# Performance work log

Hardware: AMD Instinct MI355X
Metric: run time of the kernel (lower is better)

## Reference

```python
"""One inference step of a 4-layer chunk-causal hybrid streaming encoder trunk.

Layer i uses token mixer (i mod 2): even layers = multi-head latent attention (MLA,
DeepSeek-V3 style, low-rank q and kv compression plus a decoupled shared rotary key),
odd layers = multi-scale causal pooling mixer (PoolFormer style, windows 2/4/8/16 over
four channel groups). Every layer is followed by a gated ConvFFN (causal depthwise
conv, width 3, between up-projection and SiLU gate). Sandwich RMSNorm around every
sub-layer; the post-norm output is added to the residual.

Inputs:
  x_prompt    (BATCH, SEQ, D_MODEL)            first SEQ frames of BATCH new streams
  x_sample    (DEC_BATCH, DEC_SEQ, D_MODEL)    next frames of DEC_BATCH running streams
  cache_ckv   (N_MLA_LAYERS, DEC_BATCH, PAST_LEN, KV_LORA)   normalised kv latents
  cache_krope (N_MLA_LAYERS, DEC_BATCH, PAST_LEN, D_ROPE)    rotated shared keys
  state_pool  (N_POOL_LAYERS, DEC_BATCH, POOL_HIST, D_MODEL) last 15 normed pooler inputs
  state_conv  (DEPTH, DEC_BATCH, CONV_WIDTH-1, 2*D_FF)       last 2 up-projected FFN rows
  followed by the weights.
Outputs (tuple):
  y_prompt     (BATCH, SEQ, D_MODEL)
  y_sample     (DEC_BATCH, DEC_SEQ, D_MODEL)
  new_ckv_p    (N_MLA_LAYERS, BATCH, SEQ, KV_LORA)
  new_krope_p  (N_MLA_LAYERS, BATCH, SEQ, D_ROPE)
  new_pool_p   (N_POOL_LAYERS, BATCH, POOL_HIST, D_MODEL)
  new_conv_p   (DEPTH, BATCH, CONV_WIDTH-1, 2*D_FF)
  new_ckv_s    (N_MLA_LAYERS, DEC_BATCH, DEC_SEQ, KV_LORA)
  new_krope_s  (N_MLA_LAYERS, DEC_BATCH, DEC_SEQ, D_ROPE)
  new_pool_s   (N_POOL_LAYERS, DEC_BATCH, POOL_HIST, D_MODEL)
  new_conv_s   (DEPTH, DEC_BATCH, CONV_WIDTH-1, 2*D_FF)
"""
import jax, jax.numpy as jnp
from jax import lax

D_MODEL = 2048
BATCH = 8
SEQ = 4096
DEPTH = 4
DEC_BATCH = 32
DEC_SEQ = 16
PAST_LEN = 2048

CHUNK = 64
Q_BLOCK = 128
N_HEADS = 16
Q_LORA = 512
KV_LORA = 512
D_NOPE = 128
D_ROPE = 64
D_V = 128
ROPE_BASE = 10000.0
ATTN_SCALE = (D_NOPE + D_ROPE) ** -0.5
POOL_WINDOWS = (2, 4, 8, 16)
N_POOL_GROUPS = len(POOL_WINDOWS)
POOL_GROUP_DIM = D_MODEL // N_POOL_GROUPS
POOL_HIST = max(POOL_WINDOWS) - 1
D_FF = 5632
CONV_WIDTH = 3
N_MLA_LAYERS = (DEPTH + 1) // 2
N_POOL_LAYERS = DEPTH // 2
EPS = 1e-6


def rms_norm(x, g):
    xf = x.astype(jnp.float32)
    y = xf * lax.rsqrt(jnp.mean(xf * xf, axis=-1, keepdims=True) + EPS)
    return (y * g.astype(jnp.float32)).astype(x.dtype)


def rope(x, pos):
    half = D_ROPE // 2
    inv = ROPE_BASE ** (-jnp.arange(half, dtype=jnp.float32) / half)
    ang = pos[:, None] * inv[None, :]
    shape = (1, pos.shape[0]) + (1,) * (x.ndim - 3) + (half,)
    c = jnp.cos(ang).reshape(shape)
    s = jnp.sin(ang).reshape(shape)
    xf = x.astype(jnp.float32)
    x1, x2 = xf[..., :half], xf[..., half:]
    return jnp.concatenate([x1 * c - x2 * s, x1 * s + x2 * c], axis=-1).astype(x.dtype)


def chunk_mask(qpos, kpos):
    return (kpos // CHUNK)[None, :] <= (qpos // CHUNK)[:, None]


def masked_softmax(s, mask):
    s = s.astype(jnp.float32) * ATTN_SCALE
    s = jnp.where(mask[None, None], s, -jnp.inf)
    return jax.nn.softmax(s, axis=-1)


def mla_project(h, pos, w_dq, q_norm, w_uq, w_dkv, kv_norm):
    B, S, _ = h.shape
    cq = rms_norm(h @ w_dq, q_norm)
    q = (cq @ w_uq).reshape(B, S, N_HEADS, D_NOPE + D_ROPE)
    q_nope = q[..., :D_NOPE]
    q_rope = rope(q[..., D_NOPE:], pos)
    kv = h @ w_dkv
    ckv = rms_norm(kv[..., :KV_LORA], kv_norm)
    kr = rope(kv[..., KV_LORA:], pos)
    return q_nope, q_rope, ckv, kr


def mla_prompt(h, w_dq, q_norm, w_uq, w_dkv, kv_norm, w_uk, w_uv, w_o):
    B, S, _ = h.shape
    pos_i = jnp.arange(S, dtype=jnp.int32)
    q_nope, q_rope, ckv, kr = mla_project(h, pos_i.astype(jnp.float32), w_dq, q_norm, w_uq, w_dkv, kv_norm)
    k_nope = jnp.einsum('bkc,chd->bkhd', ckv, w_uk)
    v = jnp.einsum('bkc,chd->bkhd', ckv, w_uv)
    outs = []
    for j in range(S // Q_BLOCK):
        q0, q1 = j * Q_BLOCK, (j + 1) * Q_BLOCK
        s = (jnp.einsum('bqhd,bkhd->bhqk', q_nope[:, q0:q1], k_nope[:, :q1])
             + jnp.einsum('bqhr,bkr->bhqk', q_rope[:, q0:q1], kr[:, :q1]))
        p = masked_softmax(s, chunk_mask(pos_i[q0:q1], pos_i[:q1])).astype(v.dtype)
        outs.append(jnp.einsum('bhqk,bkhd->bqhd', p, v[:, :q1]))
    o = jnp.concatenate(outs, axis=1).reshape(B, S, N_HEADS * D_V)
    return o @ w_o, ckv, kr


def mla_sample(h, cache_ckv, cache_kr, w_dq, q_norm, w_uq, w_dkv, kv_norm, w_uk, w_uv, w_o):
    B, S, _ = h.shape
    P = cache_ckv.shape[1]
    qpos = P + jnp.arange(S, dtype=jnp.int32)
    kpos = jnp.arange(P + S, dtype=jnp.int32)
    q_nope, q_rope, ckv, kr = mla_project(h, qpos.astype(jnp.float32), w_dq, q_norm, w_uq, w_dkv, kv_norm)
    ckv_all = jnp.concatenate([cache_ckv, ckv], axis=1)
    kr_all = jnp.concatenate([cache_kr, kr], axis=1)
    q_lat = jnp.einsum('bqhd,chd->bqhc', q_nope, w_uk)
    s = (jnp.einsum('bqhc,bkc->bhqk', q_lat, ckv_all)
         + jnp.einsum('bqhr,bkr->bhqk', q_rope, kr_all))
    p = masked_softmax(s, chunk_mask(qpos, kpos)).astype(ckv_all.dtype)
    o_lat = jnp.einsum('bhqk,bkc->bqhc', p, ckv_all)
    o = jnp.einsum('bqhc,chd->bqhd', o_lat, w_uv).reshape(B, S, N_HEADS * D_V)
    return o @ w_o, ckv, kr


def pool_mix(h, hist, pos0, w_pool, scale):
    B, S, D = h.shape
    Hh = hist.shape[1]
    xcat = jnp.concatenate([hist, h], axis=1)
    T = Hh + S
    pos = (pos0 - Hh) + jnp.arange(T, dtype=jnp.float32)
    xg = xcat.astype(jnp.float32).reshape(B, T, N_POOL_GROUPS, POOL_GROUP_DIM)
    cs = jnp.cumsum(xg, axis=1)
    means = []
    for g, w in enumerate(POOL_WINDOWS):
        csg = cs[:, :, g]
        lag = jnp.pad(csg, ((0, 0), (w, 0), (0, 0)))[:, :T]
        cnt = jnp.minimum(jnp.float32(w), pos + 1.0)
        means.append(((csg - lag) / cnt[None, :, None])[:, Hh:])
    mean = jnp.stack(means, axis=2)
    d = (mean - xg[:, Hh:]).astype(h.dtype)
    y = jnp.einsum('bsgc,gcd->bsgd', d, w_pool).reshape(B, S, D) * scale
    return y, xcat[:, T - POOL_HIST:]


def conv_ffn(h, hist, w_up, conv_w, conv_b, w_down):
    S = h.shape[1]
    up = h @ w_up
    upad = jnp.concatenate([hist, up], axis=1)
    c = conv_b
    for k in range(CONV_WIDTH):
        c = c + conv_w[k] * upad[:, k:k + S]
    gate, val = c[..., :D_FF], c[..., D_FF:]
    out = (jax.nn.silu(gate) * val) @ w_down
    return out, upad[:, upad.shape[1] - (CONV_WIDTH - 1):]


def setup_inputs(seed: int = 0) -> dict:
    key = jax.random.key(seed)
    ks = jax.random.split(key, 21)
    f32 = jnp.float32

    def nrm(k, shape, scale=1.0):
        return jax.random.normal(k, shape, f32) * scale

    NM, NP = N_MLA_LAYERS, N_POOL_LAYERS
    return {
        "x_prompt": nrm(ks[0], (BATCH, SEQ, D_MODEL)),
        "x_sample": nrm(ks[1], (DEC_BATCH, DEC_SEQ, D_MODEL)),
        "cache_ckv": nrm(ks[2], (NM, DEC_BATCH, PAST_LEN, KV_LORA)),
        "cache_krope": nrm(ks[3], (NM, DEC_BATCH, PAST_LEN, D_ROPE)),
        "state_pool": nrm(ks[4], (NP, DEC_BATCH, POOL_HIST, D_MODEL)),
        "state_conv": nrm(ks[5], (DEPTH, DEC_BATCH, CONV_WIDTH - 1, 2 * D_FF)),
        "norm_g": 1.0 + nrm(ks[6], (DEPTH, 4, D_MODEL), 0.05),
        "mla_w_dq": nrm(ks[7], (NM, D_MODEL, Q_LORA), D_MODEL ** -0.5),
        "mla_q_norm": 1.0 + nrm(ks[8], (NM, Q_LORA), 0.05),
        "mla_w_uq": nrm(ks[9], (NM, Q_LORA, N_HEADS * (D_NOPE + D_ROPE)), Q_LORA ** -0.5),
        "mla_w_dkv": nrm(ks[10], (NM, D_MODEL, KV_LORA + D_ROPE), D_MODEL ** -0.5),
        "mla_kv_norm": 1.0 + nrm(ks[11], (NM, KV_LORA), 0.05),
        "mla_w_uk": nrm(ks[12], (NM, KV_LORA, N_HEADS, D_NOPE), KV_LORA ** -0.5),
        "mla_w_uv": nrm(ks[13], (NM, KV_LORA, N_HEADS, D_V), KV_LORA ** -0.5),
        "mla_w_o": nrm(ks[14], (NM, N_HEADS * D_V, D_MODEL), (N_HEADS * D_V) ** -0.5),
        "pool_w": nrm(ks[15], (NP, N_POOL_GROUPS, POOL_GROUP_DIM, POOL_GROUP_DIM), POOL_GROUP_DIM ** -0.5),
        "pool_scale": 1.0 + nrm(ks[16], (NP, D_MODEL), 0.1),
        "ffn_w_up": nrm(ks[17], (DEPTH, D_MODEL, 2 * D_FF), D_MODEL ** -0.5),
        "ffn_conv_w": nrm(ks[18], (DEPTH, CONV_WIDTH, 2 * D_FF), CONV_WIDTH ** -0.5),
        "ffn_conv_b": nrm(ks[19], (DEPTH, 2 * D_FF), 0.01),
        "ffn_w_down": nrm(ks[20], (DEPTH, D_FF, D_MODEL), D_FF ** -0.5),
    }


def reference(x_prompt, x_sample, cache_ckv, cache_krope, state_pool, state_conv, norm_g,
              mla_w_dq, mla_q_norm, mla_w_uq, mla_w_dkv, mla_kv_norm, mla_w_uk, mla_w_uv, mla_w_o,
              pool_w, pool_scale, ffn_w_up, ffn_conv_w, ffn_conv_b, ffn_w_down):
    xp, xs = x_prompt, x_sample
    B = xp.shape[0]
    ckv_p, kr_p, ckv_s, kr_s = [], [], [], []
    pool_p, pool_s, conv_p, conv_s = [], [], [], []
    for i in range(DEPTH):
        g = norm_g[i]
        hp = rms_norm(xp, g[0])
        hs = rms_norm(xs, g[0])
        j = i // 2
        if i % 2 == 0:
            w = (mla_w_dq[j], mla_q_norm[j], mla_w_uq[j], mla_w_dkv[j], mla_kv_norm[j],
                 mla_w_uk[j], mla_w_uv[j], mla_w_o[j])
            mp, c_p, r_p = mla_prompt(hp, *w)
            ms, c_s, r_s = mla_sample(hs, cache_ckv[j], cache_krope[j], *w)
            ckv_p.append(c_p); kr_p.append(r_p); ckv_s.append(c_s); kr_s.append(r_s)
        else:
            mp, st_p = pool_mix(hp, hp[:, :0], 0, pool_w[j], pool_scale[j])
            ms, st_s = pool_mix(hs, state_pool[j], PAST_LEN, pool_w[j], pool_scale[j])
            pool_p.append(st_p); pool_s.append(st_s)
        xp = xp + rms_norm(mp, g[1])
        xs = xs + rms_norm(ms, g[1])
        hp = rms_norm(xp, g[2])
        hs = rms_norm(xs, g[2])
        zero_hist = jnp.zeros((B, CONV_WIDTH - 1, 2 * D_FF), hp.dtype)
        fp, cv_p = conv_ffn(hp, zero_hist, ffn_w_up[i], ffn_conv_w[i], ffn_conv_b[i], ffn_w_down[i])
        fs, cv_s = conv_ffn(hs, state_conv[i], ffn_w_up[i], ffn_conv_w[i], ffn_conv_b[i], ffn_w_down[i])
        conv_p.append(cv_p); conv_s.append(cv_s)
        xp = xp + rms_norm(fp, g[3])
        xs = xs + rms_norm(fs, g[3])
    return (xp, xs,
            jnp.stack(ckv_p), jnp.stack(kr_p), jnp.stack(pool_p), jnp.stack(conv_p),
            jnp.stack(ckv_s), jnp.stack(kr_s), jnp.stack(pool_s), jnp.stack(conv_s))
```

## Files before the change

kernel.hip:

```cpp
#define DBL_MASK 0u
#ifndef MK_PER_PHASE
#define MK_PER_PHASE 0
#endif
#include <hip/hip_runtime.h>
#include <cstdio>
#include <cstdint>
namespace pg8 {
#define PG8_LAS __attribute__((address_space(3)))
#define PG8_GAS __attribute__((address_space(1)))
typedef unsigned short bf16_t;
typedef short bf16x8 __attribute__((ext_vector_type(8)));
typedef float f32x4 __attribute__((ext_vector_type(4)));
typedef unsigned u32x4 __attribute__((ext_vector_type(4)));
typedef unsigned u32x2 __attribute__((ext_vector_type(2)));
constexpr int BM = 256, BK = 64, HALF = 128, HTB = HALF * BK * 2  , STAGE_BYTES = 8 * HTB, NXCD = 8, WGM = 8;

__host__ __device__ __forceinline__ int lds_byte(int r, int c) { const int st = (r >> 4) * 2 + (c >> 5), rr = r & 15, cc = c & 31, ob = rr * 64 + cc * 2; return st * 1024 + (ob ^ (((ob >> 9) & 1) << 5)); }
__host__ __device__ __forceinline__ void stage_rc(int b, int& R, int& C) { const int st = b / 1024, sb = b % 1024, swz = sb ^ (((sb >> 9) & 1) << 5); R = (st >> 1) * 16 + swz / 64; C = (st & 1) * 32 + (swz % 64) / 2; }
__host__ __device__ __forceinline__ int perm32(int rho) { const int n = rho >> 4, i = rho & 15; return 8 * (i >> 2) + 4 * n + (i & 3); }

struct Unit { int pm, pn; };

struct OrderBase {
    int nM, nN, nwg, G, c;
    __device__ __forceinline__ void init(int nM_, int nN_, int G_, int c_) { nM = nM_; nN = nN_; nwg = nM * nN; G = G_; c = c_; }
    __device__ __forceinline__ bool next(int i, Unit& u) const {
        const long L = (long)i * G + c; if (L >= nwg) return false;
        int wgid = (int)L; { const int q = nwg / NXCD, r = nwg % NXCD, xcd = wgid % NXCD, off = wgid / NXCD; wgid = (xcd < r ? xcd * (q + 1) : r * (q + 1) + (xcd - r) * q) + off; }
        const int nig = WGM * nN, gid = wgid / nig, fm = gid * WGM, gsz = (nM - fm) < WGM ? (nM - fm) : WGM;
        u.pm = fm + ((wgid % nig) % gsz); u.pn = (wgid % nig) / gsz; return true;
    }
    __device__ __forceinline__ void a_ready(const Unit&) const {}
    __device__ __forceinline__ void done(const Unit&) const {}
};
struct SchedPlain : OrderBase {
    const char* A; const char* B; int lda, ldb, K;
    __device__ __forceinline__ const char* a_ptr(const Unit& u) const { return A + (size_t)u.pm * 256 * lda * 2; }
    __device__ __forceinline__ const char* b_ptr(const Unit& u) const { return B + (size_t)u.pn * 256 * ldb * 2; }
};
struct SchedBatch : OrderBase {
    const char* A; const char* B; int lda, ldb, K; size_t b_pm;
    __device__ __forceinline__ const char* a_ptr(const Unit& u) const { return A + (size_t)u.pm * 256 * lda * 2; }
    __device__ __forceinline__ const char* b_ptr(const Unit& u) const { return B + (size_t)u.pm * b_pm + (size_t)u.pn * 256 * ldb * 2; }
};
struct SchedQlat : OrderBase {
    const char* A; const char* B; int lda, ldb, K;
    __device__ __forceinline__ const char* a_ptr(const Unit& u) const { return A + ((size_t)(u.pm & 1) * 256 * lda + (size_t)(u.pm >> 1) * 192) * 2; }
    __device__ __forceinline__ const char* b_ptr(const Unit& u) const { return B + ((size_t)(u.pm >> 1) * 512 + (size_t)u.pn * 256) * ldb * 2; }
};
struct SchedOV : OrderBase {
    const char* A; const char* B; int lda, ldb, K;
    __device__ __forceinline__ const char* a_ptr(const Unit& u) const { return A + (size_t)u.pm * 256 * lda * 2; }
    __device__ __forceinline__ const char* b_ptr(const Unit& u) const { return B + (size_t)(u.pm >> 2) * 256 * ldb * 2; }
};
struct SchedPool : OrderBase {
    const char* A; const char* B; int lda, ldb, K;
    __device__ __forceinline__ const char* a_ptr(const Unit& u) const { return A + ((size_t)u.pm * 256 * lda + (size_t)(u.pn >> 1) * 512) * 2; }
    __device__ __forceinline__ const char* b_ptr(const Unit& u) const { return B + (size_t)u.pn * 256 * ldb * 2; }
};

struct SchedSplit : OrderBase {
    const char* A; const char* B; int lda, ldb, K;
    __device__ __forceinline__ const char* a_ptr(const Unit& u) const { return A + ((size_t)(u.pm & 1) * 256 * lda + (size_t)(u.pm >> 1) * K) * 2; }
    __device__ __forceinline__ const char* b_ptr(const Unit& u) const { return B + ((size_t)u.pn * 256 * ldb + (size_t)(u.pm >> 1) * K) * 2; }
};

__device__ __forceinline__ unsigned cvt_pk_bf16(float lo, float hi) { unsigned r; asm volatile("v_cvt_pk_bf16_f32 %0, %1, %2" : "=v"(r) : "v"(lo), "v"(hi)); return r; }

struct EpiF32 {
    static constexpr bool PERM = false, APERM = false, AFTER_DRAIN = false;
    float* C; int ldc;
    __device__ __forceinline__ void operator()(const f32x4 (&acc)[2][2][4][2], const Unit& u, int wr, int wc, int fr, int fq) const {
        const int row0 = u.pm * BM + wr * 64 + fr, col0 = u.pn * BM + wc * 32 + 4 * fq;
#pragma unroll
        for (int ai = 0; ai < 2; ++ai)
#pragma unroll
            for (int m = 0; m < 4; ++m) { float* rowp = C + (size_t)(row0 + ai * HALF + m * 16) * ldc + col0;
#pragma unroll
                for (int bj = 0; bj < 2; ++bj)
#pragma unroll
                    for (int n = 0; n < 2; ++n) *(PG8_GAS f32x4*)(rowp + bj * HALF + n * 16) = acc[ai][bj][m][n]; }
    }
};
struct EpiSlab {
    static constexpr bool PERM = false, APERM = false, AFTER_DRAIN = false;
    float* C;
    __device__ __forceinline__ void operator()(const f32x4 (&acc)[2][2][4][2], const Unit& u, int wr, int wc, int fr, int fq) const {
        float* base = C + ((size_t)(u.pm >> 1) * 512 + (u.pm & 1) * 256 + wr * 64 + fr) * 2048 + u.pn * BM + wc * 32 + 4 * fq;
#pragma unroll
        for (int ai = 0; ai < 2; ++ai)
#pragma unroll
            for (int m = 0; m < 4; ++m) { float* rowp = base + (size_t)(ai * HALF + m * 16) * 2048;
#pragma unroll
                for (int bj = 0; bj < 2; ++bj)
#pragma unroll
                    for (int n = 0; n < 2; ++n) *(PG8_GAS f32x4*)(rowp + bj * HALF + n * 16) = acc[ai][bj][m][n]; }
    }
};
template <int MODE> struct EpiB {
    static constexpr bool PERM = true, APERM = false, AFTER_DRAIN = false;
    bf16_t* O; int ldc; const float* scale;
    __device__ __forceinline__ void operator()(const f32x4 (&acc)[2][2][4][2], const Unit& u, int wr, int wc, int fr, int fq) const {
        f32x4 sv[2][2];
        if (MODE == 0) {
#pragma unroll
            for (int bj = 0; bj < 2; ++bj)
#pragma unroll
                for (int n = 0; n < 2; ++n) sv[bj][n] = scale ? *(const PG8_GAS f32x4*)(scale + u.pn * BM + bj * HALF + wc * 32 + 8 * fq + 4 * n) : (f32x4){1.f, 1.f, 1.f, 1.f};
        }
#pragma unroll
        for (int ai = 0; ai < 2; ++ai)
#pragma unroll
            for (int m = 0; m < 4; ++m) {
                const int r = ai * HALF + wr * 64 + m * 16 + fr;
#pragma unroll
                for (int bj = 0; bj < 2; ++bj) {
                    const int c = bj * HALF + wc * 32 + 8 * fq;
                    bf16_t* p;
                    if (MODE == 0) p = O + (size_t)(u.pm * BM + r) * ldc + u.pn * BM + c;
                    else if (MODE == 1) { const int tok = 256 * (u.pm & 1) + r; p = O + (size_t)((tok >> 4) * 256 + (u.pm >> 1) * 16 + (tok & 15)) * 640 + u.pn * BM + c; }
                    else if (MODE == 2) { p = O + (size_t)((r >> 4) * 512 + 16 * u.pm + (r & 15)) * 512 + u.pn * BM + c; }
                    else { const int tok = 256 * (u.pm & 1) + r; p = O + (size_t)(32768 + tok) * 2048 + (u.pm >> 1) * 128 + (c & 127); }
                    if (MODE == 3 && bj != ((u.pm >> 1) & 1)) continue;
                    f32x4 v0 = acc[ai][bj][m][0], v1 = acc[ai][bj][m][1];
                    if (MODE == 0) { v0 = v0 * sv[bj][0]; v1 = v1 * sv[bj][1]; }
                    u32x4 w; w.x = cvt_pk_bf16(v0[0], v0[1]); w.y = cvt_pk_bf16(v0[2], v0[3]); w.z = cvt_pk_bf16(v1[0], v1[1]); w.w = cvt_pk_bf16(v1[2], v1[3]);
                    *(PG8_GAS u32x4*)p = w;
                }
            }
    }
};
struct EpiKV {
    static constexpr bool PERM = true, APERM = false, AFTER_DRAIN = false;
    bf16_t* K2; bf16_t* V2;
    __device__ __forceinline__ void operator()(const f32x4 (&acc)[2][2][4][2], const Unit& u, int wr, int wc, int fr, int fq) const {
#pragma unroll
        for (int ai = 0; ai < 2; ++ai)
#pragma unroll
            for (int m = 0; m < 4; ++m) {
                const size_t t = (size_t)u.pm * BM + ai * HALF + wr * 64 + m * 16 + fr;
#pragma unroll
                for (int bj = 0; bj < 2; ++bj) {
                    const int d = wc * 32 + 8 * fq;
                    bf16_t* p = u.pn < 8 ? K2 + t * 3072 + (2 * u.pn + bj) * 192 + d : V2 + t * 2048 + (u.pn - 8) * BM + bj * HALF + d;
                    const f32x4 v0 = acc[ai][bj][m][0], v1 = acc[ai][bj][m][1];
                    u32x4 w; w.x = cvt_pk_bf16(v0[0], v0[1]); w.y = cvt_pk_bf16(v0[2], v0[3]); w.z = cvt_pk_bf16(v1[0], v1[1]); w.w = cvt_pk_bf16(v1[2], v1[3]);
                    *(PG8_GAS u32x4*)p = w;
                }
            }
    }
};
struct EpiQRope {
    static constexpr bool PERM = true, APERM = false, AFTER_DRAIN = false;
    bf16_t* O; const float* ctab; const float* stab;
    __device__ __forceinline__ void operator()(const f32x4 (&acc)[2][2][4][2], const Unit& u, int wr, int wc, int fr, int fq) const {
#pragma unroll
        for (int bj = 0; bj < 2; ++bj) {
            const int c = u.pn * BM + bj * HALF + wc * 32 + 8 * fq;
            const int k32 = (u.pn * 8 + bj * 4 + wc) % 6;
            const bool rope = k32 >= 4;
            const int i0 = ((k32 - 4) * 32 + 8 * fq) >> 1;
#pragma unroll
            for (int ai = 0; ai < 2; ++ai)
#pragma unroll
                for (int m = 0; m < 4; ++m) {
                    const int t = u.pm * BM + ai * HALF + wr * 64 + m * 16 + fr;
                    f32x4 v0 = acc[ai][bj][m][0], v1 = acc[ai][bj][m][1];
                    if (rope) {
                        const int pos = t < 32768 ? (t & 4095) : 2048 + ((t - 32768) & 15);
                        const f32x4 cs = *(const PG8_GAS f32x4*)(ctab + pos * 32 + i0), sn = *(const PG8_GAS f32x4*)(stab + pos * 32 + i0);
                        const float a0 = v0[0], b0 = v0[1], a1 = v0[2], b1 = v0[3], a2 = v1[0], b2 = v1[1], a3 = v1[2], b3 = v1[3];
                        v0[0] = a0 * cs[0] - b0 * sn[0]; v0[1] = a0 * sn[0] + b0 * cs[0];
                        v0[2] = a1 * cs[1] - b1 * sn[1]; v0[3] = a1 * sn[1] + b1 * cs[1];
                        v1[0] = a2 * cs[2] - b2 * sn[2]; v1[1] = a2 * sn[2] + b2 * cs[2];
                        v1[2] = a3 * cs[3] - b3 * sn[3]; v1[3] = a3 * sn[3] + b3 * cs[3];
                    }
                    u32x4 w; w.x = cvt_pk_bf16(v0[0], v0[1]); w.y = cvt_pk_bf16(v0[2], v0[3]); w.z = cvt_pk_bf16(v1[0], v1[1]); w.w = cvt_pk_bf16(v1[2], v1[3]);
                    *(PG8_GAS u32x4*)(O + (size_t)t * 3072 + c) = w;
                }
        }
    }
};
template <int CTRL> __device__ __forceinline__ float dppf(float x) { return __builtin_bit_cast(float, __builtin_amdgcn_update_dpp(0, __builtin_bit_cast(int, x), CTRL, 0xf, 0xf, false)); }
__device__ __forceinline__ f32x4 ror1(f32x4 x) { return (f32x4){dppf<0x121>(x[0]), dppf<0x121>(x[1]), dppf<0x121>(x[2]), dppf<0x121>(x[3])}; }
__device__ __forceinline__ f32x4 ror2(f32x4 x) { return (f32x4){dppf<0x122>(x[0]), dppf<0x122>(x[1]), dppf<0x122>(x[2]), dppf<0x122>(x[3])}; }
__device__ __forceinline__ f32x4 sel4(bool c, f32x4 a, f32x4 b) { return (f32x4){c ? a[0] : b[0], c ? a[1] : b[1], c ? a[2] : b[2], c ? a[3] : b[3]}; }
__device__ __forceinline__ float silu_mul(float g, float v) { const float e = __builtin_amdgcn_exp2f(g * -1.4426950408889634f); return g * __builtin_amdgcn_rcpf(1.0f + e) * v; }
template <int CTRL> __device__ __forceinline__ float dpp_old(float old, float x) { return __builtin_bit_cast(float, __builtin_amdgcn_update_dpp(__builtin_bit_cast(int, old), __builtin_bit_cast(int, x), CTRL, 0xf, 0xf, false)); }
__device__ __forceinline__ f32x4 shr1_old(f32x4 old, f32x4 x) { return (f32x4){dpp_old<0x111>(old[0], x[0]), dpp_old<0x111>(old[1], x[1]), dpp_old<0x111>(old[2], x[2]), dpp_old<0x111>(old[3], x[3])}; }
struct EpiUp {
    static constexpr bool PERM = true, APERM = true, AFTER_DRAIN = false;
    bf16_t* act; bf16_t* bnd_first; bf16_t* bnd_last; const float* cw; const float* cb; const float* hist; float* oconv_p; float* oconv_s; const float* rs;
    __device__ __forceinline__ void operator()(const f32x4 (&acc)[2][2][4][2], const Unit& u, int wr, int wc, int fr, int fq) const {
        const bool sample = u.pm >= 128;
        const int colh = wc * 32 + 8 * fq, jg = u.pn * 128 + colh, np = u.pn * 256 + colh;
        u32x2 stash[2][4];
        const f32x4 zero4 = (f32x4){0.f, 0.f, 0.f, 0.f};
#pragma unroll
        for (int n = 0; n < 2; ++n) {
            const int jc = jg + 4 * n;
            const f32x4 w0g = *(const PG8_GAS f32x4*)(cw + jc), w1g = *(const PG8_GAS f32x4*)(cw + 11264 + jc), w2g = *(const PG8_GAS f32x4*)(cw + 2 * 11264 + jc), bg = *(const PG8_GAS f32x4*)(cb + jc);
            const f32x4 w0v = *(const PG8_GAS f32x4*)(cw + 5632 + jc), w1v = *(const PG8_GAS f32x4*)(cw + 11264 + 5632 + jc), w2v = *(const PG8_GAS f32x4*)(cw + 2 * 11264 + 5632 + jc), bv = *(const PG8_GAS f32x4*)(cb + 5632 + jc);
#pragma unroll
            for (int ai = 0; ai < 2; ++ai) {
                const int strip = u.pm * 4 + ai * 2 + wr;
                const f32x4 r4 = *(const PG8_GAS f32x4*)(rs + u.pm * BM + ai * HALF + wr * 64 + 4 * fr);
                const f32x4 xg0 = acc[ai][0][0][n] * r4[0], xg1 = acc[ai][0][1][n] * r4[1], xg2 = acc[ai][0][2][n] * r4[2], xg3 = acc[ai][0][3][n] * r4[3];
                const f32x4 xv0 = acc[ai][1][0][n] * r4[0], xv1 = acc[ai][1][1][n] * r4[1], xv2 = acc[ai][1][2][n] * r4[2], xv3 = acc[ai][1][3][n] * r4[3];
                f32x4 pg3 = shr1_old(zero4, xg3), pg2 = shr1_old(zero4, xg2), pv3 = shr1_old(zero4, xv3), pv2 = shr1_old(zero4, xv2);
                if (sample) {
                    const int sb = (u.pm - 128) * 16 + ai * 8 + wr * 4 + (fr >> 2);
                    if ((fr & 3) == 0) { const float* hp = hist + (size_t)sb * 2 * 11264 + jc;
                        pg2 = *(const PG8_GAS f32x4*)(hp); pg3 = *(const PG8_GAS f32x4*)(hp + 11264); pv2 = *(const PG8_GAS f32x4*)(hp + 5632); pv3 = *(const PG8_GAS f32x4*)(hp + 11264 + 5632); }
                    if ((fr & 3) == 3) { float* op = oconv_s + (size_t)(sb * 2) * 11264 + jc; *(PG8_GAS f32x4*)op = xg2; *(PG8_GAS f32x4*)(op + 5632) = xv2; *(PG8_GAS f32x4*)(op + 11264) = xg3; *(PG8_GAS f32x4*)(op + 11264 + 5632) = xv3; }
                } else {
                    if (fr == 0) { bf16_t* bp = bnd_first + (size_t)(strip * 2) * 11264 + np + 4 * n;
                        u32x2 a; a.x = cvt_pk_bf16(xg0[0], xg0[1]); a.y = cvt_pk_bf16(xg0[2], xg0[3]); *(PG8_GAS u32x2*)bp = a;
                        u32x2 b; b.x = cvt_pk_bf16(xv0[0], xv0[1]); b.y = cvt_pk_bf16(xv0[2], xv0[3]); *(PG8_GAS u32x2*)(bp + 128) = b;
                        u32x2 c; c.x = cvt_pk_bf16(xg1[0], xg1[1]); c.y = cvt_pk_bf16(xg1[2], xg1[3]); *(PG8_GAS u32x2*)(bp + 11264) = c;
                        u32x2 d; d.x = cvt_pk_bf16(xv1[0], xv1[1]); d.y = cvt_pk_bf16(xv1[2], xv1[3]); *(PG8_GAS u32x2*)(bp + 11264 + 128) = d; }
                    if (fr == 15) { bf16_t* bp = bnd_last + (size_t)(strip * 2) * 11264 + np + 4 * n;
                        u32x2 a; a.x = cvt_pk_bf16(xg2[0], xg2[1]); a.y = cvt_pk_bf16(xg2[2], xg2[3]); *(PG8_GAS u32x2*)bp = a;
                        u32x2 b; b.x = cvt_pk_bf16(xv2[0], xv2[1]); b.y = cvt_pk_bf16(xv2[2], xv2[3]); *(PG8_GAS u32x2*)(bp + 128) = b;
                        u32x2 c; c.x = cvt_pk_bf16(xg3[0], xg3[1]); c.y = cvt_pk_bf16(xg3[2], xg3[3]); *(PG8_GAS u32x2*)(bp + 11264) = c;
                        u32x2 d; d.x = cvt_pk_bf16(xv3[0], xv3[1]); d.y = cvt_pk_bf16(xv3[2], xv3[3]); *(PG8_GAS u32x2*)(bp + 11264 + 128) = d;
                        if ((strip & 63) == 63) { float* op = oconv_p + (size_t)((strip >> 6) * 2) * 11264 + jc; *(PG8_GAS f32x4*)op = xg2; *(PG8_GAS f32x4*)(op + 5632) = xv2; *(PG8_GAS f32x4*)(op + 11264) = xg3; *(PG8_GAS f32x4*)(op + 11264 + 5632) = xv3; } }
                }
                const f32x4 cg0 = bg + w0g * pg2 + w1g * pg3 + w2g * xg0, cv0 = bv + w0v * pv2 + w1v * pv3 + w2v * xv0;
                const f32x4 cg1 = bg + w0g * pg3 + w1g * xg0 + w2g * xg1, cv1 = bv + w0v * pv3 + w1v * xv0 + w2v * xv1;
                const f32x4 cg2 = bg + w0g * xg0 + w1g * xg1 + w2g * xg2, cv2 = bv + w0v * xv0 + w1v * xv1 + w2v * xv2;
                const f32x4 cg3 = bg + w0g * xg1 + w1g * xg2 + w2g * xg3, cv3 = bv + w0v * xv1 + w1v * xv2 + w2v * xv3;
                const f32x4 cgs[4] = {cg0, cg1, cg2, cg3}, cvs[4] = {cv0, cv1, cv2, cv3};
#pragma unroll
                for (int m = 0; m < 4; ++m) {
                    u32x2 pk; pk.x = cvt_pk_bf16(silu_mul(cgs[m][0], cvs[m][0]), silu_mul(cgs[m][1], cvs[m][1])); pk.y = cvt_pk_bf16(silu_mul(cgs[m][2], cvs[m][2]), silu_mul(cgs[m][3], cvs[m][3]));
                    if (n == 0) stash[ai][m] = pk;
                    else if (sample || m >= 2 || fr != 0) { const int t = u.pm * BM + ai * HALF + wr * 64 + 4 * fr + m;
                        u32x4 w; w.x = stash[ai][m].x; w.y = stash[ai][m].y; w.z = pk.x; w.w = pk.y; *(PG8_GAS u32x4*)(act + (size_t)t * 5632 + jg) = w; }
                }
            }
        }
    }
};

template <class Epi, class Sched, bool ALIGN_EPI = true>
__device__ __forceinline__ void gemm_phase(PG8_LAS unsigned char* lds, const Sched& S, const Epi& E) {
    int tid_ = threadIdx.x; asm volatile("" : "+v"(tid_));
    const int tid = tid_, wid = __builtin_amdgcn_readfirstlane(tid >> 6), lane = tid & 63, wr = wid >> 2, wc = wid & 3, fr = lane & 15, fq = lane >> 4;
    const int K = S.K, nt = K / BK, lda = S.lda, ldb = S.ldb;
    unsigned voffA[2], voffB[2];
#pragma unroll
    for (int i = 0; i < 2; ++i) { int R, C; stage_rc(tid * 16 + i * 8192, R, C); const int Rb = Epi::PERM ? ((R & ~31) + perm32(R & 31)) : R;
        const int Ra = Epi::APERM ? ((R & ~63) + 4 * (R & 15) + ((R >> 4) & 3)) : R;
        voffA[i] = (unsigned)(Ra * lda + C) * 2u; voffB[i] = (unsigned)(Rb * ldb + C) * 2u; }
    const size_t kstep = (size_t)(BK * 2);
    const size_t hA = (size_t)HALF * lda * 2, hB = (size_t)HALF * ldb * 2;
    const unsigned ldsw = (unsigned)wid * 1024u;
    const int aoff = lds_byte(wr * 64 + fr, fq * 8), boff = lds_byte(wc * 32 + fr, fq * 8);
#define PG8_SA(b, h) (((b) * 2 + (h)) * HTB)
#define PG8_SB(b, h) ((4 + (b) * 2 + (h)) * HTB)
#define PG8_STAGE(bufoff, gbase, voff) do { _Pragma("unroll") for (int _i = 0; _i < 2; ++_i) \
        __builtin_amdgcn_global_load_lds((const unsigned*)((const char*)(gbase) + (voff)[_i]), (PG8_LAS unsigned*)(lds + (bufoff) + ldsw + _i * 8192), 16, 0, 0); } while (0)
#define PG8_LDA(dst, b, h) do { _Pragma("unroll") for (int m = 0; m < 4; ++m) _Pragma("unroll") for (int k = 0; k < 2; ++k) dst[m][k] = *(const PG8_LAS bf16x8*)(lds + PG8_SA(b, h) + aoff + m * 2048 + k * 1024); } while (0)
#define PG8_LDB(dst, b, h) do { _Pragma("unroll") for (int n = 0; n < 2; ++n) _Pragma("unroll") for (int k = 0; k < 2; ++k) dst[n][k] = *(const PG8_LAS bf16x8*)(lds + PG8_SB(b, h) + boff + n * 2048 + k * 1024); } while (0)
#define PG8_MMA(ai, bj, At, Bt) do { __builtin_amdgcn_s_setprio(1); _Pragma("unroll") for (int m = 0; m < 4; ++m) _Pragma("unroll") for (int n = 0; n < 2; ++n) _Pragma("unroll") for (int k = 0; k < 2; ++k) \
        acc[ai][bj][m][n] = __builtin_amdgcn_mfma_f32_16x16x32_bf16(Bt[n][k], At[m][k], acc[ai][bj][m][n], 0, 0, 0); __builtin_amdgcn_s_setprio(0); } while (0)
#define PG8_WAIT_V(n) asm volatile("s_waitcnt vmcnt(" #n ")" ::: "memory")
#define PG8_WAIT_L(n) asm volatile("s_waitcnt lgkmcnt(" #n ")" ::: "memory")
#define PG8_BAR __builtin_amdgcn_s_barrier()
#define PG8_SCHED __builtin_amdgcn_sched_barrier(0)
    Unit cur, nxt; int ui = 0;
    if (!S.next(0, cur)) return;
    f32x4 acc[2][2][4][2];
#pragma unroll
    for (int a = 0; a < 2; ++a)
#pragma unroll
        for (int b = 0; b < 2; ++b)
#pragma unroll
            for (int m = 0; m < 4; ++m)
#pragma unroll
                for (int n = 0; n < 2; ++n) acc[a][b][m][n] = (f32x4){0.f, 0.f, 0.f, 0.f};
    bf16x8 At[4][2], B0[2][2], B1[2][2];
    const char* cA = S.a_ptr(cur); const char* cB = S.b_ptr(cur);
    S.a_ready(cur);
    PG8_STAGE(PG8_SB(0, 0), cB, voffB); PG8_STAGE(PG8_SB(0, 1), cB + hB, voffB); PG8_STAGE(PG8_SA(0, 0), cA, voffA); PG8_STAGE(PG8_SA(0, 1), cA + hA, voffA);
    if (wr == 1) PG8_BAR;
    PG8_WAIT_V(2); PG8_BAR;
    PG8_STAGE(PG8_SB(1, 0), cB + kstep, voffB); PG8_STAGE(PG8_SA(1, 0), cA + kstep, voffA); PG8_STAGE(PG8_SB(1, 1), cB + hB + kstep, voffB);
    PG8_WAIT_V(6); PG8_BAR;
    for (;;) {
        const bool has_next = S.next(ui + 1, nxt);
        const char* nA = has_next ? S.a_ptr(nxt) : cA; const char* nB = has_next ? S.b_ptr(nxt) : cB;
        for (int t = 0; t < nt; t += 2) {
            const bool last = (t == nt - 2);
            const char* a1 = cA + (size_t)(t + 1) * kstep;
            const char* a2 = last ? nA : cA + (size_t)(t + 2) * kstep; const char* b2 = last ? nB : cB + (size_t)(t + 2) * kstep;
            const char* a3 = a2 + kstep; const char* b3 = b2 + kstep;
            if (last && has_next) S.a_ready(nxt);
            PG8_LDB(B0, 0, 0); PG8_LDB(B1, 0, 1); PG8_SCHED; PG8_LDA(At, 0, 0); PG8_STAGE(PG8_SA(1, 1), a1 + hA, voffA);
            PG8_WAIT_V(8); PG8_WAIT_L(0); PG8_BAR; PG8_MMA(0, 0, At, B0); PG8_MMA(0, 1, At, B1); PG8_BAR; PG8_SCHED;
            PG8_LDA(At, 0, 1); PG8_STAGE(PG8_SB(0, 0), b2, voffB); PG8_STAGE(PG8_SB(0, 1), b2 + hB, voffB); PG8_STAGE(PG8_SA(0, 0), a2, voffA);
            PG8_WAIT_V(8); PG8_WAIT_L(0); PG8_BAR; PG8_MMA(1, 0, At, B0); PG8_MMA(1, 1, At, B1); PG8_BAR; PG8_SCHED;
            PG8_LDB(B0, 1, 0); PG8_LDB(B1, 1, 1); PG8_SCHED; PG8_LDA(At, 1, 0); PG8_STAGE(PG8_SA(0, 1), a2 + hA, voffA);
            PG8_WAIT_V(8); PG8_WAIT_L(0); PG8_BAR; PG8_MMA(0, 0, At, B0); PG8_MMA(0, 1, At, B1); PG8_BAR; PG8_SCHED;
            PG8_LDA(At, 1, 1); PG8_STAGE(PG8_SB(1, 0), b3, voffB); PG8_STAGE(PG8_SB(1, 1), b3 + hB, voffB); PG8_STAGE(PG8_SA(1, 0), a3, voffA);
            PG8_WAIT_V(8); PG8_WAIT_L(0); PG8_BAR; PG8_MMA(1, 0, At, B0); PG8_MMA(1, 1, At, B1); PG8_BAR; PG8_SCHED;
        }
        if constexpr (ALIGN_EPI) { if (wr == 0) PG8_BAR; }
        E(acc, cur, wr, wc, fr, fq); S.done(cur);
        if (!has_next) break;
#pragma unroll
        for (int a = 0; a < 2; ++a)
#pragma unroll
            for (int b = 0; b < 2; ++b)
#pragma unroll
                for (int m = 0; m < 4; ++m)
#pragma unroll
                    for (int n = 0; n < 2; ++n) acc[a][b][m][n] = (f32x4){0.f, 0.f, 0.f, 0.f};
        cur = nxt; cA = nA; cB = nB; ++ui;
        if constexpr (ALIGN_EPI) { if (wr == 1) PG8_BAR; }
    }
    PG8_WAIT_V(0);
    if constexpr (!ALIGN_EPI) { if (wr == 0) PG8_BAR; }
    PG8_BAR;
#undef PG8_SA
#undef PG8_SB
#undef PG8_STAGE
#undef PG8_LDA
#undef PG8_LDB
#undef PG8_MMA
#undef PG8_WAIT_V
#undef PG8_WAIT_L
#undef PG8_BAR
#undef PG8_SCHED
}
}
namespace att {
#define ATT_LAS __attribute__((address_space(3)))
typedef unsigned short bf16;
using bf16x8 = __attribute__((ext_vector_type(8))) short;
using s16x4  = __attribute__((ext_vector_type(4))) short;
using f32x16 = __attribute__((ext_vector_type(16))) float;
using u32x4  = __attribute__((ext_vector_type(4))) unsigned;
constexpr int NW = 8, QBLK = 32, KVBLK = 64;
constexpr float SCALE = 0.07216878364870322f;
constexpr float THR = 8.f;
constexpr int LDQ = 3072, LDK = 3072, LDV = 2048, LDO = 2048;
constexpr int SHM_V = KVBLK * 128 * 2, SHM_K = KVBLK * 192 * 2, OFF_K = 0, OFF_V = 2 * SHM_K, OFF_WS = OFF_V + 3 * SHM_V, SHM_ATTN = OFF_WS + NW * 64 * 4;
#define KSWZ(row, colB) ((row) * 384 + ((colB) ^ (((row) & 7) << 4)))
#define SBAR() __builtin_amdgcn_sched_barrier(0)
__device__ __forceinline__ int crow(int r, int hi) { return (r & 3) + 8 * (r >> 2) + 4 * hi; }
__device__ __forceinline__ unsigned cvtpk(float lo, float hi) { unsigned r; asm volatile("v_cvt_pk_bf16_f32 %0, %1, %2" : "=v"(r) : "v"(lo), "v"(hi)); return r; }
__device__ __forceinline__ __amdgpu_buffer_rsrc_t mk_rsrc(const void* p) {
  const unsigned long a = (unsigned long)p; const unsigned lo = __builtin_amdgcn_readfirstlane((unsigned)a), hi = __builtin_amdgcn_readfirstlane((unsigned)(a >> 32));
  return __builtin_amdgcn_make_buffer_rsrc((void*)(((unsigned long)hi << 32) | lo), (short)0, 0x7fffffff, 0x00020000);
}
__device__ __forceinline__ bf16x8 ld8(const bf16* p) { return *(const __attribute__((address_space(1))) bf16x8*)p; }

__device__ __forceinline__ void partialSM(f32x16& p0, f32x16& p1, float& m_reg, float& mn, float& alpha, bool dead) {
  constexpr float C = SCALE * 1.4426950408889634f;
  if (dead) {
#pragma unroll
    for (int r = 0; r < 16; ++r) { p0[r] = -__builtin_inff(); p1[r] = -__builtin_inff(); }
  }
  float pmax = p0[0];
#pragma unroll
  for (int r = 1; r < 16; ++r) pmax = fmaxf(pmax, p0[r]);
#pragma unroll
  for (int r = 0; r < 16; ++r) pmax = fmaxf(pmax, p1[r]);
  { auto rr = __builtin_amdgcn_permlane32_swap(__float_as_uint(pmax), __float_as_uint(pmax), false, false);
    pmax = fmaxf(__uint_as_float(rr[0]), __uint_as_float(rr[1])); }
  if (__builtin_expect(__all(pmax - m_reg <= THR / SCALE), 1)) { mn = m_reg; alpha = 1.f; }
  else { mn = fmaxf(m_reg, pmax); alpha = __builtin_amdgcn_exp2f((m_reg - mn) * C); m_reg = mn; }
  float mnC = -mn * C;
#pragma unroll
  for (int r = 0; r < 16; ++r) p0[r] = fmaf(p0[r], C, mnC);
#pragma unroll
  for (int r = 0; r < 16; ++r) p1[r] = fmaf(p1[r], C, mnC);
#pragma unroll
  for (int r = 0; r < 16; ++r) p0[r] = __builtin_amdgcn_exp2f(p0[r]);
}
__device__ __forceinline__ void finishSM(f32x16& p0, f32x16& p1, float alpha, float& l_reg, bf16x8& pa0, bf16x8& pa1, bf16x8& pa2, bf16x8& pa3) {
#pragma unroll
  for (int r = 0; r < 16; ++r) p1[r] = __builtin_amdgcn_exp2f(p1[r]);
  float ps = 0;
#pragma unroll
  for (int r = 0; r < 16; ++r) ps += p0[r];
#pragma unroll
  for (int r = 0; r < 16; ++r) ps += p1[r];
  { auto rr = __builtin_amdgcn_permlane32_swap(__float_as_uint(ps), __float_as_uint(ps), false, false);
    ps = __uint_as_float(rr[0]) + __uint_as_float(rr[1]); }
  l_reg = l_reg * alpha + ps;
#define PK4(P, BASE, OUT) do { unsigned a0 = cvtpk(P[BASE + 0], P[BASE + 1]), a1 = cvtpk(P[BASE + 2], P[BASE + 3]);   \
    unsigned b0 = cvtpk(P[BASE + 4], P[BASE + 5]), b1 = cvtpk(P[BASE + 6], P[BASE + 7]);                              \
    auto r0 = __builtin_amdgcn_permlane32_swap(a0, b0, false, false); auto r1 = __builtin_amdgcn_permlane32_swap(a1, b1, false, false); \
    u32x4 w = {r0[0], r1[0], r0[1], r1[1]}; OUT = *reinterpret_cast<bf16x8*>(&w); } while (0)
  PK4(p0, 0, pa0); PK4(p0, 8, pa1); PK4(p1, 0, pa2); PK4(p1, 8, pa3);
#undef PK4
}
__device__ __forceinline__ void qkt(f32x16& p0, f32x16& p1, const ATT_LAS char* Ks, const bf16x8* qr, int r32, int hi) {
  p0 = f32x16{}; p1 = f32x16{};
  bf16x8 ka = *reinterpret_cast<const ATT_LAS bf16x8*>(Ks + KSWZ(r32, hi * 16)), kb = *reinterpret_cast<const ATT_LAS bf16x8*>(Ks + KSWZ(32 + r32, hi * 16));
#pragma unroll
  for (int d0 = 0; d0 < 12; ++d0) {
    bf16x8 na = ka, nb = kb;
    if (d0 < 11) { const int cb = ((d0 + 1) * 16 + hi * 8) * 2;
      na = *reinterpret_cast<const ATT_LAS bf16x8*>(Ks + KSWZ(r32, cb)); nb = *reinterpret_cast<const ATT_LAS bf16x8*>(Ks + KSWZ(32 + r32, cb)); }
    p0 = __builtin_amdgcn_mfma_f32_32x32x16_bf16(ka, qr[d0], p0, 0, 0, 0);
    p1 = __builtin_amdgcn_mfma_f32_32x32x16_bf16(kb, qr[d0], p1, 0, 0, 0);
    ka = na; kb = nb; }
}
__device__ __forceinline__ int v_st(int k, int c) { const int kk = (k & ~0xC) | ((k & 4) << 1) | ((k & 8) >> 1); return ((kk >> 3) * 4 + (c >> 5)) * 512 + ((kk & 7) * 32 + (c & 31)) * 2; }
__device__ __forceinline__ int v_rd_base(int lane) { return ((lane & 3) << 3) | (((lane >> 2) & 3) << 6) | (((lane >> 4) & 1) << 5) | (((lane >> 5) & 1) << 8); }
constexpr int v_rd_off(int d0, int ks, int half) { return d0 * 512 + ks * 4096 + half * 2048; }
template <int OFF> __device__ __forceinline__ s16x4 tr_read(int vb) {
  s16x4 r; asm volatile("ds_read_b64_tr_b16 %0, %1 offset:%2" : "=&v"(r) : "v"(vb), "i"(OFF) : "memory"); return r;
}
template <int D0> __device__ __forceinline__ void pv_one(f32x16& od, int vb, bf16x8 pa0, bf16x8 pa1, bf16x8 pa2, bf16x8 pa3) {
  const s16x4 l0 = tr_read<v_rd_off(D0, 0, 0)>(vb), h0 = tr_read<v_rd_off(D0, 0, 1)>(vb), l1 = tr_read<v_rd_off(D0, 1, 0)>(vb), h1 = tr_read<v_rd_off(D0, 1, 1)>(vb);
  const s16x4 l2 = tr_read<v_rd_off(D0, 2, 0)>(vb), h2 = tr_read<v_rd_off(D0, 2, 1)>(vb), l3 = tr_read<v_rd_off(D0, 3, 0)>(vb), h3 = tr_read<v_rd_off(D0, 3, 1)>(vb);
  asm volatile("s_waitcnt lgkmcnt(0)" ::: "memory"); SBAR();
#define PK(L, H) (bf16x8){L[0], L[1], L[2], L[3], H[0], H[1], H[2], H[3]}
  od = __builtin_amdgcn_mfma_f32_32x32x16_bf16(pa0, PK(l0, h0), od, 0, 0, 0);
  od = __builtin_amdgcn_mfma_f32_32x32x16_bf16(pa1, PK(l1, h1), od, 0, 0, 0);
  od = __builtin_amdgcn_mfma_f32_32x32x16_bf16(pa2, PK(l2, h2), od, 0, 0, 0);
  od = __builtin_amdgcn_mfma_f32_32x32x16_bf16(pa3, PK(l3, h3), od, 0, 0, 0);
#undef PK
}
__device__ __forceinline__ void pv_d0(f32x16* o, int vb, bf16x8 pa0, bf16x8 pa1, bf16x8 pa2, bf16x8 pa3) {
  pv_one<0>(o[0], vb, pa0, pa1, pa2, pa3); pv_one<1>(o[1], vb, pa0, pa1, pa2, pa3); pv_one<2>(o[2], vb, pa0, pa1, pa2, pa3); pv_one<3>(o[3], vb, pa0, pa1, pa2, pa3);
}

__device__ __forceinline__ void attn_unit(const bf16* __restrict__ Qb, const bf16* __restrict__ Kh, const bf16* __restrict__ Vh,
                                          bf16* __restrict__ Ob, int NT, int qb, ATT_LAS char* lds) {
  int tid_ = threadIdx.x; asm volatile("" : "+v"(tid_));
  const int tid = tid_, wid = __builtin_amdgcn_readfirstlane(tid >> 6), lane = tid & 63, r32 = lane & 31, hi = lane >> 5;
  const int lim = 4 * qb + (wid >> 1);
  ATT_LAS char* K_lds = lds + OFF_K; ATT_LAS char* V_lds = lds + OFF_V;
  ATT_LAS float* ws = (ATT_LAS float*)(lds + OFF_WS) + wid * 64; ATT_LAS float* li_l = ws; ATT_LAS float* al_l = ws + 32;
  unsigned ko[3], vo[2];
#pragma unroll
  for (int i = 0; i < 3; ++i) { const int s = i * 512 + tid, row = s / 24, cs = s - row * 24, c = (cs & ~7) | ((cs ^ row) & 7); ko[i] = (unsigned)(row * (LDK * 2) + c * 16); }
#pragma unroll
  for (int i = 0; i < 2; ++i) { const int B = (i * 512 + tid) * 16, sub = B >> 9, within = B & 511, kk = (sub >> 2) * 8 + (within >> 6), k = (kk & ~0xC) | ((kk & 4) << 1) | ((kk & 8) >> 1), col = (sub & 3) * 32 + ((within & 63) >> 1);
    vo[i] = (unsigned)(k * (LDV * 2) + col * 2); }
  const int ldsw = wid * 1024;
#define DMA(t, vs) do { const char* kt_ = (const char*)Kh + (size_t)(t) * (KVBLK * LDK * 2); const char* vt_ = (const char*)Vh + (size_t)(t) * (KVBLK * LDV * 2); \
    ATT_LAS char* kd_ = K_lds + ((t) & 1) * SHM_K + ldsw; ATT_LAS char* vd_ = V_lds + (vs) * SHM_V + ldsw; \
    _Pragma("unroll") for (int i_ = 0; i_ < 3; ++i_) __builtin_amdgcn_global_load_lds((const __attribute__((address_space(1))) unsigned*)(kt_ + ko[i_]), (ATT_LAS unsigned*)(kd_ + i_ * 8192), 16, 0, 0); \
    _Pragma("unroll") for (int i_ = 0; i_ < 2; ++i_) __builtin_amdgcn_global_load_lds((const __attribute__((address_space(1))) unsigned*)(vt_ + vo[i_]), (ATT_LAS unsigned*)(vd_ + i_ * 8192), 16, 0, 0); } while (0)
#define WAITBAR() do { asm volatile("s_waitcnt vmcnt(0)" ::: "memory"); __builtin_amdgcn_s_barrier(); asm volatile("" ::: "memory"); } while (0)
#define RESC(a) do { if (__any((a) < 1.f)) { if (hi == 0) al_l[r32] = (a); asm volatile("s_waitcnt lgkmcnt(0)" ::: "memory"); \
    _Pragma("unroll") for (int d = 0; d < 4; ++d) _Pragma("unroll") for (int r = 0; r < 16; ++r) o[d][r] *= al_l[crow(r, hi)]; } } while (0)
  DMA(0, 0);
  float m_reg = -1e30f, l_reg = 0; f32x16 o[4] = {}; bf16x8 qr[12];
  const bf16* Qw = Qb + (long)(wid * QBLK + r32) * LDQ + hi * 8;
#pragma unroll
  for (int d0 = 0; d0 < 12; ++d0) qr[d0] = ld8(Qw + d0 * 16);
  const int vb0 = (int)(unsigned)(unsigned long)V_lds + v_rd_base(lane);
  f32x16 pA0, pA1, pB0, pB1; float mnA, mnB, alA, alB; bf16x8 pa0, pa1, pa2, pa3;
  WAITBAR();
#pragma unroll
  for (int d0 = 0; d0 < 12; ++d0) asm volatile("" : "+v"(qr[d0]));
  DMA(1, 1);
  qkt(pA0, pA1, K_lds, qr, r32, hi); partialSM(pA0, pA1, m_reg, mnA, alA, false);
  int vsn = 2, vsp = 0;
  for (int j = 1; j + 1 < NT; j += 2) {
    WAITBAR();
    DMA(j + 1, vsn); vsn = vsn == 2 ? 0 : vsn + 1;
    SBAR(); qkt(pB0, pB1, K_lds + SHM_K, qr, r32, hi);
    finishSM(pA0, pA1, alA, l_reg, pa0, pa1, pa2, pa3); SBAR();
    pv_d0(o, vb0 + vsp * SHM_V, pa0, pa1, pa2, pa3); vsp = vsp == 2 ? 0 : vsp + 1; partialSM(pB0, pB1, m_reg, mnB, alB, j > lim);
    RESC(alB);
    WAITBAR();
    DMA(j + 2, vsn); vsn = vsn == 2 ? 0 : vsn + 1;
    SBAR(); qkt(pA0, pA1, K_lds, qr, r32, hi);
    finishSM(pB0, pB1, alB, l_reg, pa0, pa1, pa2, pa3); SBAR();
    pv_d0(o, vb0 + vsp * SHM_V, pa0, pa1, pa2, pa3); vsp = vsp == 2 ? 0 : vsp + 1; partialSM(pA0, pA1, m_reg, mnA, alA, j + 1 > lim);
    RESC(alA);
  }
  WAITBAR();
  SBAR(); qkt(pB0, pB1, K_lds + SHM_K, qr, r32, hi);
  finishSM(pA0, pA1, alA, l_reg, pa0, pa1, pa2, pa3); SBAR();
  pv_d0(o, vb0 + vsp * SHM_V, pa0, pa1, pa2, pa3); vsp = vsp == 2 ? 0 : vsp + 1; partialSM(pB0, pB1, m_reg, mnB, alB, NT - 1 > lim);
  RESC(alB);
  finishSM(pB0, pB1, alB, l_reg, pa0, pa1, pa2, pa3); SBAR();
  pv_d0(o, vb0 + vsp * SHM_V, pa0, pa1, pa2, pa3);
  if (hi == 0) li_l[r32] = l_reg; asm volatile("s_waitcnt lgkmcnt(0)" ::: "memory");
  float rli[16];
#pragma unroll
  for (int r = 0; r < 16; ++r) rli[r] = __builtin_amdgcn_rcpf(li_l[crow(r, hi)]);
  bf16* Ow = Ob + (long)(wid * QBLK) * LDO;
#pragma unroll
  for (int r = 0; r < 16; ++r) { const int orow = crow(r, hi);
#pragma unroll
    for (int d0 = 0; d0 < 4; ++d0) { const float v = o[d0][r] * rli[r]; unsigned u = __float_as_uint(v); u = (u + 0x7fffu + ((u >> 16) & 1u)) >> 16; ((__attribute__((address_space(1))) bf16*)Ow)[(long)orow * LDO + d0 * 32 + r32] = (bf16)u; } }
  asm volatile("s_waitcnt lgkmcnt(0)" ::: "memory"); __builtin_amdgcn_s_barrier(); asm volatile("" ::: "memory");
#undef DMA
#undef WAITBAR
#undef RESC
}
#undef KSWZ
#undef SBAR
}
constexpr int NWAVES = 8;
constexpr int TP = 32768, TS = 512, T = TP + TS, DM = 2048, DFF = 5632, NUP = 2 * DFF, SEQ = 4096;
constexpr float EPS = 1e-6f;
static_assert((2048 + 16 - 1) / 64 == 2048 / 64, "all cache keys and new keys of a sample stream lie in chunks <= the query chunk: the chunk mask is all-true for the sample streams");
constexpr size_t O_Y = 0, O_CKV_P = O_Y + (size_t)T * DM, O_KR_P = O_CKV_P + (size_t)2 * TP * 512, O_POOL_P = O_KR_P + (size_t)2 * TP * 64, O_CONV_P = O_POOL_P + (size_t)2 * 8 * 15 * DM,
                 O_CKV_S = O_CONV_P + (size_t)4 * 8 * 2 * NUP, O_KR_S = O_CKV_S + (size_t)2 * TS * 512, O_POOL_S = O_KR_S + (size_t)2 * TS * 64, O_CONV_S = O_POOL_S + (size_t)2 * 32 * 15 * DM,
                 O_END = O_CONV_S + (size_t)4 * 32 * 2 * NUP;
static_assert(O_END == 112558080, "d_out size");
constexpr size_t MiB = 1u << 20;
constexpr size_t WS_CTL = 0, CTL_ZERO_BYTES = 1 * MiB;
constexpr size_t WS_ROPE = 1 * MiB;
constexpr size_t WS_RS = 2 * MiB;
constexpr size_t WS_W = 3 * MiB;
constexpr size_t W_MLA = 24 * MiB;
constexpr size_t WO_DQKV = 0, WO_UQ = 5 * MiB, WO_UKV = 8 * MiB, WO_UK2 = 12 * MiB, WO_O = 16 * MiB;
constexpr size_t WS_WPOOL = WS_W + 2 * W_MLA;
constexpr size_t WS_WFFN = WS_WPOOL + 4 * MiB, WO_UP = 0, WO_DOWN = 44 * MiB;
constexpr size_t WS_HB = WS_WFFN + 66 * MiB;
constexpr size_t WS_MB = WS_HB + 130 * MiB;
constexpr size_t WS_S = WS_MB, WS_P = WS_MB + 72 * MiB;
constexpr size_t WS_BND = WS_MB + 130 * MiB;
constexpr size_t WS_XB = WS_BND + 44 * MiB;
constexpr size_t WS_SLAB = WS_XB + 130 * MiB;
constexpr size_t WS_BIG = WS_SLAB + 44 * MiB;
constexpr size_t WS_ACT = WS_BIG;
constexpr size_t WS_Q = WS_BIG, WS_CQ = WS_BIG + 196 * MiB, WS_CKVB = WS_BIG + 229 * MiB, WS_KRB = WS_BIG + 261 * MiB, WS_K2 = WS_BIG + 265 * MiB, WS_V2 = WS_K2 + 192 * MiB;
constexpr size_t WS_KALL = WS_K2, WS_VT = WS_K2 + 90 * MiB, WS_QLAT = WS_K2 + 162 * MiB, WS_OL = WS_K2 + 172 * MiB;
constexpr size_t WS_END = WS_V2 + 128 * MiB;
static_assert(WS_HB == 121 * MiB && WS_END == 1184 * MiB, "ws map");
static_assert((size_t)T * 1280 * 4 <= 174 * MiB && (size_t)T * 5632 * 2 <= WS_END - WS_BIG && (size_t)T * 3072 * 2 + 4096 <= 196 * MiB && (size_t)11 * 512 * 2048 * 4 <= 44 * MiB && WS_OL + 8 * MiB <= WS_V2, "ws aliases");
constexpr int CW_BAR = 4096;

#define GAS __attribute__((address_space(1)))
#define LAS __attribute__((address_space(3)))
typedef unsigned short bf16;
typedef unsigned v4u __attribute__((ext_vector_type(4)));
typedef unsigned v2u __attribute__((ext_vector_type(2)));
typedef float f32x4 __attribute__((ext_vector_type(4)));
typedef short bf16x8 __attribute__((ext_vector_type(8)));
#define LDS_WAIT() asm volatile("s_waitcnt lgkmcnt(0)" ::: "memory")
#define VM_WAIT() asm volatile("s_waitcnt vmcnt(0)" ::: "memory")
__device__ __forceinline__ unsigned f2bf(float f) { unsigned u = __builtin_bit_cast(unsigned, f); return (u + 0x7fffu + ((u >> 16) & 1u)) >> 16; }
__device__ __forceinline__ unsigned pk2(float lo, float hi) { return f2bf(lo) | (f2bf(hi) << 16); }
__device__ __forceinline__ float bflo(unsigned w) { return __builtin_bit_cast(float, w << 16); }
__device__ __forceinline__ float bfhi(unsigned w) { return __builtin_bit_cast(float, w & 0xffff0000u); }

#define XB_TMO      128
#define XB_XCNT(j)  (256  + 64 * (j))
#define XB_XSUB(j)  (1280 + 64 * (j))
#define XB_XGEN(j)  (2304 + 64 * (j))
#define XB_TOP      3328
#define XB_TOPGEN   3392
#define XCD_BAR_WORDS 3456
#define XB_SPIN_CAP (1u << 18)
__device__ __forceinline__ unsigned xb_ld(unsigned* p)              { return __hip_atomic_load(p, __ATOMIC_RELAXED, __HIP_MEMORY_SCOPE_AGENT); }
__device__ __forceinline__ unsigned xb_add(unsigned* p, unsigned v) { return __hip_atomic_fetch_add(p, v, __ATOMIC_RELAXED, __HIP_MEMORY_SCOPE_AGENT); }
__device__ __forceinline__ unsigned xb_xcc_id() { return (unsigned)__builtin_amdgcn_s_getreg((3 << 11) | 20) & 0xFu; }
#define XB_SPIN(cond, bar) do { unsigned _sp = 0; while (cond) { __builtin_amdgcn_s_sleep(1); \
    if ((++_sp & 255u) == 0u) { if (xb_ld(&(bar)[XB_TMO])) break; if (_sp > XB_SPIN_CAP) { atomicAdd(&(bar)[XB_TMO], 1u); break; } } } } while (0)
struct XcdBarrier { unsigned* bar; unsigned x; volatile LAS unsigned* st; };
__device__ __forceinline__ XcdBarrier xcd_barrier_post(unsigned* bar, volatile LAS unsigned* st) {
    XcdBarrier b; b.bar = bar; b.x = xb_xcc_id(); b.st = st;
    if (threadIdx.x == 0) (void)xb_add(&bar[XB_XCNT(b.x)], 1u);
    return b;
}
__device__ __forceinline__ void xcd_barrier_complete(unsigned* bar, unsigned x, unsigned& nloc, unsigned& nx) {
    const unsigned G = gridDim.x * gridDim.y * gridDim.z;
    unsigned sum, cnt, mine, sp = 0u;
    for (;;) {
        sum = 0u; cnt = 0u; mine = 0u;
#pragma unroll
        for (unsigned j = 0; j < 16; ++j) { const unsigned c = xb_ld(&bar[XB_XCNT(j)]); sum += c; cnt += (c > 0u) ? 1u : 0u; mine = (j == x) ? c : mine; }
        if (sum == G) break;
        __builtin_amdgcn_s_sleep(1);
        if ((++sp & 255u) == 0u) { if (xb_ld(&bar[XB_TMO])) break; if (sp > XB_SPIN_CAP) { atomicAdd(&bar[XB_TMO], 1u); break; } }
    }
    nloc = mine > 0u ? mine : 1u; nx = cnt > 0u ? cnt : 1u;
}
__device__ __forceinline__ void xcd_barrier(const XcdBarrier& b) {
    asm volatile("s_waitcnt vmcnt(0)" ::: "memory");
    __syncthreads();
    if (threadIdx.x == 0) {
        unsigned* bar = b.bar;
        __builtin_amdgcn_s_waitcnt(0);
        unsigned nloc = b.st[0], nx = b.st[1];
        if (nloc == 0u) { xcd_barrier_complete(bar, b.x, nloc, nx); b.st[0] = nloc; b.st[1] = nx; }
        const unsigned old = xb_add(&bar[XB_XSUB(b.x)], 1u);
        const unsigned gen = old / nloc;
        if (old + 1u == (gen + 1u) * nloc) {
            __builtin_amdgcn_fence(__ATOMIC_RELEASE, "agent");
            asm volatile("s_waitcnt vmcnt(0)" ::: "memory");
            const unsigned og = xb_add(&bar[XB_TOP], 1u);
            const unsigned tg = og / nx;
            if (og + 1u == (tg + 1u) * nx) xb_add(&bar[XB_TOPGEN], 1u);
            else XB_SPIN(xb_ld(&bar[XB_TOPGEN]) == tg, bar);
            __builtin_amdgcn_fence(__ATOMIC_ACQUIRE, "agent");
            xb_add(&bar[XB_XGEN(b.x)], 1u);
            asm volatile("s_waitcnt vmcnt(0)" ::: "memory");
        } else {
            XB_SPIN(xb_ld(&bar[XB_XGEN(b.x)]) == gen, bar);
            __builtin_amdgcn_fence(__ATOMIC_ACQUIRE, "agent");
            asm volatile("s_waitcnt vmcnt(0)" ::: "memory");
        }
    }
    __syncthreads();
}

constexpr int RING_OFF = 0, RING_BYTES = 131072;
constexpr int LDSCTL_OFF = RING_BYTES, MISC_OFF = LDSCTL_OFF + 320;
constexpr int LDS_BYTES = 147456;
static_assert(att::SHM_ATTN <= RING_BYTES, "attention scratch fits the ring");

struct Frame {
    LAS unsigned char* lds;
    int tid, lane, wave;
    int vcu, G;
    float* out; unsigned char* ws;
};
constexpr int PTR_OFF = MISC_OFF + 256;
__device__ __forceinline__ const float* inp(const Frame& F, int i) {
    int off = PTR_OFF + 8 * i; asm volatile("" : "+s"(off));
    const unsigned long long v = *(const LAS unsigned long long*)(F.lds + off);
    const unsigned lo = __builtin_amdgcn_readfirstlane((unsigned)v), hi = __builtin_amdgcn_readfirstlane((unsigned)(v >> 32));
    return (const float*)(((unsigned long long)hi << 32) | lo);
}
__device__ __forceinline__ void frame_lanes(Frame& F) {
    int t = threadIdx.x; asm volatile("" : "+v"(t)); F.tid = t; F.lane = t & 63; F.wave = __builtin_amdgcn_readfirstlane(t >> 6);
    unsigned long long w = (unsigned long long)F.ws, o = (unsigned long long)F.out; unsigned l = (unsigned)(unsigned long long)F.lds; int g = F.G, v = F.vcu;
    asm volatile("" : "+s"(w), "+s"(o), "+s"(l), "+s"(g), "+s"(v));
    F.ws = (unsigned char*)w; F.out = (float*)o; F.lds = (LAS unsigned char*)(unsigned long long)l; F.G = g; F.vcu = v;
}
__device__ __forceinline__ float shx(float v, int o, int lane) { return __builtin_bit_cast(float, __builtin_amdgcn_ds_bpermute((lane ^ o) << 2, __builtin_bit_cast(int, v))); }
__device__ __forceinline__ float wave_sum(float v, int lane) {
#pragma unroll
    for (int o = 1; o < 64; o <<= 1) v += shx(v, o, lane);
    return v;
}
__device__ __forceinline__ float wave_max(float v, int lane) {
#pragma unroll
    for (int o = 1; o < 64; o <<= 1) v = fmaxf(v, shx(v, o, lane));
    return v;
}

__device__ __forceinline__ int dest_row(int map, int row_off, int n) {
    if (map == 1) { return n < DFF ? ((n >> 7) * 256 + (n & 127)) : (((n - DFF) >> 7) * 256 + 128 + ((n - DFF) & 127)); }
    if (map == 2) { const int h = n / 192, d = n - h * 192; if (d < 128) return n; const int i = d - 128; return h * 192 + 128 + (i < 32 ? 2 * i : 2 * (i - 32) + 1); }
    return row_off + n;
}
__device__ __forceinline__ void transpose_item(const float* W, int ldw, bf16* WT, int ldt, int map, int row_off, int kb, int nb, LAS float* scr, int lane, const float* ks = nullptr) {
    const int k0 = 64 * kb, n0 = 32 * nb;
#pragma unroll
    for (int i = 0; i < 8; ++i) { const int kk = 8 * i + (lane >> 3), c4 = (lane & 7) * 4; f32x4 v = *(const GAS f32x4*)(W + (size_t)(k0 + kk) * ldw + n0 + c4);
        if (ks) v = v * ((const GAS float*)ks)[k0 + kk];
        LAS float* d = scr + kk * 33 + c4; d[0] = v.x; d[1] = v.y; d[2] = v.z; d[3] = v.w; }
    LDS_WAIT(); asm volatile("" ::: "memory");
    const int c = lane & 7;
#pragma unroll
    for (int j = 0; j < 4; ++j) { const int n = (lane >> 3) + 8 * j; const LAS float* s = scr + (8 * c) * 33 + n;
        v4u o; o.x = pk2(s[0 * 33], s[1 * 33]); o.y = pk2(s[2 * 33], s[3 * 33]); o.z = pk2(s[4 * 33], s[5 * 33]); o.w = pk2(s[6 * 33], s[7 * 33]);
        *(GAS v4u*)(WT + (size_t)dest_row(map, row_off, n0 + n) * ldt + k0 + 8 * c) = o; }
    LDS_WAIT(); asm volatile("" ::: "memory");
}

__device__ __forceinline__ void p0_prologue(Frame& F) {
    frame_lanes(F);
    LAS float* scr = (LAS float*)(F.lds + RING_OFF + F.wave * 16384);
    const int gw = F.vcu * NWAVES + F.wave, NGW = F.G * NWAVES;
    {
        float* ct = (float*)(F.ws + WS_ROPE); float* st = ct + 4096 * 32;
        for (int idx = (F.vcu * NWAVES + F.wave) * 64 + F.lane; idx < 4096 * 32; idx += NGW * 64) {
            const int pos = idx >> 5, i = idx & 31;
            double inv = 1.0; for (int k = 0; k < i; ++k) inv *= 0.7498942093324558273;
            double a = (double)pos * inv;
            const double twopi = 6.283185307179586476925287; a -= twopi * __builtin_rint(a / twopi);
            const double x = a * 0.125, x2 = x * x;
            double s = x * (1.0 + x2 * (-1.0 / 6 + x2 * (1.0 / 120 + x2 * (-1.0 / 5040 + x2 * (1.0 / 362880 + x2 * (-1.0 / 39916800))))));
            double c = 1.0 + x2 * (-0.5 + x2 * (1.0 / 24 + x2 * (-1.0 / 720 + x2 * (1.0 / 40320 + x2 * (-1.0 / 3628800 + x2 * (1.0 / 479001600))))));
#pragma unroll
            for (int k = 0; k < 3; ++k) { const double s2 = 2.0 * s * c, c2 = 1.0 - 2.0 * s * s; s = s2; c = c2; }
            ((GAS float*)ct)[idx] = (float)c; ((GAS float*)st)[idx] = (float)s;
        }
    }
    constexpr int I_DQ = 32 * 16, I_DKV = 32 * 18, I_UQ = 8 * 96, I_UK = 8 * 64, I_UV = 8 * 64, I_O = 32 * 64, I_MLA = I_DQ + I_DKV + I_UQ + I_UK + I_UV + I_O;
    constexpr int I_POOL = 4 * 8 * 16;
    constexpr int NITEMS = 2 * I_MLA + 2 * I_POOL;
    for (int it = gw; it < NITEMS; it += NGW) {
        const float* W; const float* ks = nullptr; int ldw, ldt, map = 0, row_off = 0, nnb, r; bf16* WT;
        if (it < 2 * I_MLA) {
            const int j = it / I_MLA; r = it - j * I_MLA; unsigned char* wb = F.ws + WS_W + j * W_MLA;
            if (r < I_DQ) { W = inp(F, 7) + (size_t)j * 2048 * 512; ldw = 512; WT = (bf16*)(wb + WO_DQKV); ldt = 2048; nnb = 16; ks = inp(F, 6) + (size_t)(2 * j) * 4 * DM; }
            else if ((r -= I_DQ) < I_DKV) { W = inp(F, 10) + (size_t)j * 2048 * 576; ldw = 576; WT = (bf16*)(wb + WO_DQKV); ldt = 2048; nnb = 18; row_off = 512; ks = inp(F, 6) + (size_t)(2 * j) * 4 * DM; }
            else if ((r -= I_DKV) < I_UQ) { W = inp(F, 9) + (size_t)j * 512 * 3072; ldw = 3072; WT = (bf16*)(wb + WO_UQ); ldt = 512; nnb = 96; map = 2; }
            else if ((r -= I_UQ) < I_UK) { W = inp(F, 12) + (size_t)j * 512 * 2048; ldw = 2048; WT = (bf16*)(wb + WO_UKV); ldt = 512; nnb = 64; }
            else if ((r -= I_UK) < I_UV) { W = inp(F, 13) + (size_t)j * 512 * 2048; ldw = 2048; WT = (bf16*)(wb + WO_UKV); ldt = 512; nnb = 64; row_off = 2048; }
            else { r -= I_UV; W = inp(F, 14) + (size_t)j * 2048 * 2048; ldw = 2048; WT = (bf16*)(wb + WO_O); ldt = 2048; nnb = 64; }
        } else {
            r = it - 2 * I_MLA; const int jg = r / (8 * 16); r -= jg * (8 * 16);
            W = inp(F, 15) + (size_t)jg * 512 * 512; ldw = 512; WT = (bf16*)(F.ws + WS_WPOOL + (size_t)(jg >> 2) * 2 * MiB); ldt = 512; nnb = 16; row_off = (jg & 3) * 512;
        }
        transpose_item(W, ldw, WT, ldt, map, row_off, r / nnb, r % nnb, scr, F.lane, ks);
    }
    for (int row = gw; row < 2 * 8192; row += NGW) {
        const int j = row >> 13, hc = row & 8191, h = hc >> 9, c = hc & 511;
        const GAS float* src = (const GAS float*)(inp(F, 12) + (size_t)j * 512 * 2048 + (size_t)c * 2048 + h * 128 + 2 * F.lane);
        GAS unsigned* dst = (GAS unsigned*)((unsigned*)(F.ws + WS_W + j * W_MLA + WO_UK2) + (size_t)hc * 128);
        dst[F.lane] = pk2(src[0], src[1]); dst[64 + F.lane] = 0u;
    }
}

__device__ __forceinline__ void convert_ffn(Frame& F, int L) {
    LAS float* scr = (LAS float*)(F.lds + RING_OFF + F.wave * 16384);
    const int gw = F.vcu * NWAVES + F.wave, NGW = F.G * NWAVES;
    constexpr int I_UP = 32 * 352, I_DN = 88 * 64;
    const float* wu = inp(F, 17) + (size_t)L * 2048 * NUP; const float* wd = inp(F, 20) + (size_t)L * DFF * 2048; const float* g2 = inp(F, 6) + (size_t)(L * 4 + 2) * DM;
    for (int it = gw; it < I_UP + I_DN; it += NGW) {
        if (it < I_UP) transpose_item(wu, NUP, (bf16*)(F.ws + WS_WFFN + WO_UP), 2048, 1, 0, it / 352, it % 352, scr, F.lane, g2);
        else { const int r = it - I_UP; transpose_item(wd, 2048, (bf16*)(F.ws + WS_WFFN + WO_DOWN), DFF, 0, 0, r / 64, r % 64, scr, F.lane); }
    }
}
__device__ __forceinline__ void norm0_phase(Frame& F) {
    frame_lanes(F);
    const int gw = F.vcu * NWAVES + F.wave, NGW = F.G * NWAVES;
    const float* xp = inp(F, 0); const float* xs = inp(F, 1);
    bf16* XB = (bf16*)(F.ws + WS_XB); float* RS = (float*)(F.ws + WS_RS);
    for (int row = gw; row < T; row += NGW) {
        const float* xin = row < TP ? xp + (size_t)row * DM : xs + (size_t)(row - TP) * DM;
        f32x4 x[8]; float s2 = 0.f;
#pragma unroll
        for (int j = 0; j < 8; ++j) x[j] = *(const GAS f32x4*)(xin + (F.lane + 64 * j) * 4);
#pragma unroll
        for (int j = 0; j < 8; ++j) s2 += (x[j].x * x[j].x + x[j].y * x[j].y) + (x[j].z * x[j].z + x[j].w * x[j].w);
        const float r2 = 1.0f / sqrtf(wave_sum(s2, F.lane) * (1.0f / DM) + EPS);
#pragma unroll
        for (int j = 0; j < 8; ++j) { v2u w; w.x = pk2(x[j].x, x[j].y); w.y = pk2(x[j].z, x[j].w); *(GAS v2u*)(XB + (size_t)row * DM + (F.lane + 64 * j) * 4) = w; }
        if (F.lane == 0) ((GAS float*)RS)[row] = r2;
    }
}
template <bool LAST, bool POOLST>
__device__ __forceinline__ void norm_phase(Frame& F, const bf16* mres, const float* slab, int ns, const float* g_post, const float* g_pre, float* pool_p, float* pool_s, bool poison, bool dry = false) {
    frame_lanes(F);
    const int gw = F.vcu * NWAVES + F.wave, NGW = F.G * NWAVES;
    bf16* XB = (bf16*)(F.ws + WS_XB); bf16* XBo = dry ? (bf16*)(F.ws + WS_BIG) : XB;
    float* RS = (float*)(F.ws + WS_RS);
    f32x4 gp[8];
#pragma unroll
    for (int j = 0; j < 8; ++j) gp[j] = *(const GAS f32x4*)(g_post + (F.lane + 64 * j) * 4);
    for (int row = gw; row < T; row += NGW) {
        f32x4 x[8], mv[8];
#pragma unroll
        for (int j = 0; j < 8; ++j) { const v2u w = *(const GAS v2u*)(XB + (size_t)row * DM + (F.lane + 64 * j) * 4); x[j] = (f32x4){bflo(w.x), bfhi(w.x), bflo(w.y), bfhi(w.y)}; }
        if (ns > 0 && row >= TP) {
#pragma unroll
            for (int j = 0; j < 8; ++j) mv[j] = (f32x4){0.f, 0.f, 0.f, 0.f};
            for (int k = 0; k < ns; ++k) {
#pragma unroll
                for (int j = 0; j < 8; ++j) mv[j] = mv[j] + *(const GAS f32x4*)(slab + ((size_t)k * TS + (row - TP)) * DM + (F.lane + 64 * j) * 4); }
        } else {
#pragma unroll
            for (int j = 0; j < 8; ++j) { const v2u w = *(const GAS v2u*)(mres + (size_t)row * DM + (F.lane + 64 * j) * 4); mv[j] = (f32x4){bflo(w.x), bfhi(w.x), bflo(w.y), bfhi(w.y)}; } }
        float ss = 0.f;
#pragma unroll
        for (int j = 0; j < 8; ++j) ss += (mv[j].x * mv[j].x + mv[j].y * mv[j].y) + (mv[j].z * mv[j].z + mv[j].w * mv[j].w);
        const float r1 = 1.0f / sqrtf(wave_sum(ss, F.lane) * (1.0f / DM) + EPS);
#pragma unroll
        for (int j = 0; j < 8; ++j) x[j] = x[j] + mv[j] * r1 * gp[j];
        if (LAST) {
            if (poison) {
#pragma unroll
                for (int j = 0; j < 8; ++j) x[j] = x[j] * __builtin_nanf("");
            }
#pragma unroll
            for (int j = 0; j < 8; ++j) *(GAS f32x4*)(F.out + (size_t)row * DM + (F.lane + 64 * j) * 4) = x[j];
        } else {
#pragma unroll
            for (int j = 0; j < 8; ++j) { v2u w; w.x = pk2(x[j].x, x[j].y); w.y = pk2(x[j].z, x[j].w); *(GAS v2u*)(XBo + (size_t)row * DM + (F.lane + 64 * j) * 4) = w; }
            float s2 = 0.f;
#pragma unroll
            for (int j = 0; j < 8; ++j) s2 += (x[j].x * x[j].x + x[j].y * x[j].y) + (x[j].z * x[j].z + x[j].w * x[j].w);
            const float r2 = 1.0f / sqrtf(wave_sum(s2, F.lane) * (1.0f / DM) + EPS);
            if (F.lane == 0) ((GAS float*)RS)[row] = r2;
            if (POOLST) {
                float* ps = nullptr;
                if (row < TP) { const int s = row & (SEQ - 1); if (s >= SEQ - 15) ps = pool_p + ((size_t)(row >> 12) * 15 + (s - (SEQ - 15))) * DM; }
                else { const int qi = (row - TP) & 15; if (qi >= 1) ps = pool_s + ((size_t)((row - TP) >> 4) * 15 + (qi - 1)) * DM; }
                if (ps) {
#pragma unroll
                    for (int j = 0; j < 8; ++j) { const int c = (F.lane + 64 * j) * 4; *(GAS f32x4*)(ps + c) = x[j] * r2 * *(const GAS f32x4*)(g_pre + c); } }
            }
        }
    }
}

__device__ __forceinline__ void s1_phase(Frame& F, int j) {
    frame_lanes(F);
    const int gw = F.vcu * NWAVES + F.wave, NGW = F.G * NWAVES, lane = F.lane;
    const float* raw = (const float*)(F.ws + WS_MB);
    const float* qn = inp(F, 8) + j * 512; const float* kn = inp(F, 11) + j * 512;
    const float* ct = (const float*)(F.ws + WS_ROPE); const float* st = ct + 4096 * 32;
    bf16* CQ = (bf16*)(F.ws + WS_CQ); bf16* CKVB = (bf16*)(F.ws + WS_CKVB); bf16* KRB = (bf16*)(F.ws + WS_KRB);
    bf16* KALL = (bf16*)(F.ws + WS_KALL); bf16* VT = (bf16*)(F.ws + WS_VT);
    f32x4 gqn[2], gkn[2];
#pragma unroll
    for (int i = 0; i < 2; ++i) { gqn[i] = *(const GAS f32x4*)(qn + (lane + 64 * i) * 4); gkn[i] = *(const GAS f32x4*)(kn + (lane + 64 * i) * 4); }
    for (int row = gw; row < T; row += NGW) {
        const float* rr = raw + (size_t)row * 1280;
        f32x4 a[2], b[2]; float ssa = 0.f, ssb = 0.f;
#pragma unroll
        for (int i = 0; i < 2; ++i) { a[i] = *(const GAS f32x4*)(rr + (lane + 64 * i) * 4); b[i] = *(const GAS f32x4*)(rr + 512 + (lane + 64 * i) * 4);
            ssa += (a[i].x * a[i].x + a[i].y * a[i].y) + (a[i].z * a[i].z + a[i].w * a[i].w); ssb += (b[i].x * b[i].x + b[i].y * b[i].y) + (b[i].z * b[i].z + b[i].w * b[i].w); }
        const float rs_row = ((const GAS float*)(F.ws + WS_RS))[row];
#pragma unroll
        for (int i = 0; i < 2; ++i) { a[i] = a[i] * rs_row; b[i] = b[i] * rs_row; }
        ssa *= rs_row * rs_row; ssb *= rs_row * rs_row;
        const float kv = ((const GAS float*)rr)[1024 + lane] * rs_row;
        const float ra = 1.0f / sqrtf(wave_sum(ssa, lane) * (1.0f / 512) + EPS), rb = 1.0f / sqrtf(wave_sum(ssb, lane) * (1.0f / 512) + EPS);
        const bool prompt = row < TP;
        const int sb = (row - TP) >> 4, qi = (row - TP) & 15;
        const int pos = prompt ? (row & (SEQ - 1)) : 2048 + qi;
        float* o_ckv = prompt ? F.out + O_CKV_P + ((size_t)j * TP + row) * 512 : F.out + O_CKV_S + ((size_t)j * TS + (row - TP)) * 512;
        float* o_kr = prompt ? F.out + O_KR_P + ((size_t)j * TP + row) * 64 : F.out + O_KR_S + ((size_t)j * TS + (row - TP)) * 64;
#pragma unroll
        for (int i = 0; i < 2; ++i) {
            const int c = (lane + 64 * i) * 4;
            const f32x4 q = a[i] * ra * gqn[i]; v2u w; w.x = pk2(q.x, q.y); w.y = pk2(q.z, q.w); *(GAS v2u*)(CQ + (size_t)row * 512 + c) = w;
            const f32x4 k = b[i] * rb * gkn[i]; *(GAS f32x4*)(o_ckv + c) = k; v2u wk; wk.x = pk2(k.x, k.y); wk.y = pk2(k.z, k.w);
            if (prompt) *(GAS v2u*)(CKVB + (size_t)row * 512 + c) = wk;
            else { *(GAS v2u*)(KALL + ((size_t)sb * 2304 + 2048 + qi) * 640 + c) = wk;
                GAS bf16* vt = (GAS bf16*)(VT + ((size_t)sb * 512 + c) * 2304 + 2048 + qi); vt[0] = (bf16)(wk.x & 0xffff); vt[2304] = (bf16)(wk.x >> 16); vt[2 * 2304] = (bf16)(wk.y & 0xffff); vt[3 * 2304] = (bf16)(wk.y >> 16); }
        }
        const float other = shx(kv, 32, lane); const int i5 = lane & 31; const float cs = ((const GAS float*)ct)[pos * 32 + i5], sn = ((const GAS float*)st)[pos * 32 + i5];
        const float rot = lane < 32 ? kv * cs - other * sn : other * sn + kv * cs;
        ((GAS float*)o_kr)[lane] = rot;
        const float rot_hi = shx(rot, 32, lane);
        if (lane < 32) { const unsigned w = pk2(rot, rot_hi);
            if (prompt) ((GAS unsigned*)(KRB + (size_t)row * 64))[lane] = w; else ((GAS unsigned*)(KALL + ((size_t)sb * 2304 + 2048 + qi) * 640 + 512))[lane] = w; }
        else if (!prompt) ((GAS unsigned*)(KALL + ((size_t)sb * 2304 + 2048 + qi) * 640 + 576))[lane - 32] = 0u;
    }
    const float* cck = inp(F, 2) + (size_t)j * 32 * 2048 * 512; const float* ckr = inp(F, 3) + (size_t)j * 32 * 2048 * 64;
    for (int r = gw; r < 32 * 2304; r += NGW) {
        const int b = r / 2304, key = r - b * 2304; GAS unsigned* dst = (GAS unsigned*)(KALL + (size_t)r * 640);
        if (key < 2048) {
            const float* s = cck + ((size_t)b * 2048 + key) * 512;
#pragma unroll
            for (int i = 0; i < 2; ++i) { const f32x4 v = *(const GAS f32x4*)(s + (lane + 64 * i) * 4); v2u w; w.x = pk2(v.x, v.y); w.y = pk2(v.z, v.w); *(GAS v2u*)(dst + (lane + 64 * i) * 2) = w; }
            const float kr = ((const GAS float*)ckr)[((size_t)b * 2048 + key) * 64 + lane]; const float kh = shx(kr, 32, lane);
            if (lane < 32) dst[256 + lane] = pk2(kr, kh); else dst[288 + lane - 32] = 0u;
        } else if (key >= 2064) {
#pragma unroll
            for (int i = 0; i < 5; ++i) dst[lane + 64 * i] = 0u;
        }
    }
    { LAS float* scr = (LAS float*)(F.lds + RING_OFF + F.wave * 16384);
      for (int it = gw; it < 32 * 512; it += NGW) { const int b = it >> 9, r = it & 511;
          transpose_item(cck + (size_t)b * 2048 * 512, 512, VT + (size_t)b * 512 * 2304, 2304, 0, 0, r >> 4, r & 15, scr, lane); }
      for (int r = gw; r < 32 * 512; r += NGW) { GAS unsigned* dst = (GAS unsigned*)(VT + (size_t)r * 2304 + 2064); dst[lane] = 0u; if (lane < 56) dst[64 + lane] = 0u; }
    }
}

__device__ __forceinline__ void qlat_rope_copy(Frame& F) {
    frame_lanes(F);
    const bf16* Q = (const bf16*)(F.ws + WS_Q); bf16* QL = (bf16*)(F.ws + WS_QLAT);
    for (int idx = (F.vcu * NWAVES + F.wave) * 64 + F.lane; idx < 8192 * 16; idx += F.G * NWAVES * 64) {
        const int row = idx >> 4, ch = idx & 15, b = row >> 8, h = (row >> 4) & 15, qi = row & 15;
        v4u v = (v4u){0u, 0u, 0u, 0u};
        if (ch < 8) v = *(const GAS v4u*)(Q + (size_t)(TP + b * 16 + qi) * 3072 + h * 192 + 128 + ch * 8);
        *(GAS v4u*)(QL + (size_t)row * 640 + 512 + ch * 8) = v;
    }
}

__device__ __forceinline__ void softmax_phase(Frame& F) {
    frame_lanes(F);
    const float* S = (const float*)(F.ws + WS_S); bf16* P = (bf16*)(F.ws + WS_P);
    const int gw = F.vcu * NWAVES + F.wave, NGW = F.G * NWAVES, lane = F.lane;
    constexpr float C = att::SCALE * 1.4426950408889634f;
    for (int row = gw; row < 8192; row += NGW) {
        f32x4 v[9]; float mx = -1e30f;
#pragma unroll
        for (int j = 0; j < 9; ++j) { const int c = lane * 4 + 256 * j; v[j] = *(const GAS f32x4*)(S + (size_t)row * 2304 + c);
            if (c >= 2064) v[j] = (f32x4){-1e30f, -1e30f, -1e30f, -1e30f};
            mx = fmaxf(mx, fmaxf(fmaxf(v[j].x, v[j].y), fmaxf(v[j].z, v[j].w))); }
        mx = wave_max(mx, lane); float sum = 0.f;
#pragma unroll
        for (int j = 0; j < 9; ++j) { const int c = lane * 4 + 256 * j;
            v[j].x = __builtin_amdgcn_exp2f((v[j].x - mx) * C); v[j].y = __builtin_amdgcn_exp2f((v[j].y - mx) * C); v[j].z = __builtin_amdgcn_exp2f((v[j].z - mx) * C); v[j].w = __builtin_amdgcn_exp2f((v[j].w - mx) * C);
            if (c >= 2064) v[j] = (f32x4){0.f, 0.f, 0.f, 0.f};
            sum += (v[j].x + v[j].y) + (v[j].z + v[j].w); }
        const float inv = 1.0f / wave_sum(sum, lane);
#pragma unroll
        for (int j = 0; j < 9; ++j) { const int c = lane * 4 + 256 * j; v2u w; w.x = pk2(v[j].x * inv, v[j].y * inv); w.y = pk2(v[j].z * inv, v[j].w * inv); *(GAS v2u*)(P + (size_t)row * 2304 + c) = w; }
    }
}

__device__ __forceinline__ void pool_d_phase(Frame& F, int j, const float* g0) {
    frame_lanes(F);
    const bf16* X = (const bf16*)(F.ws + WS_XB); bf16* Dd = (bf16*)(F.ws + WS_ACT); const GAS float* RS = (const GAS float*)(F.ws + WS_RS);
    const float* hist = inp(F, 4) + (size_t)j * 32 * 15 * DM;
    const int gw = F.vcu * NWAVES + F.wave, NGW = F.G * NWAVES, lane = F.lane;
    for (int row = gw; row < T; row += NGW) {
        const bool prompt = row < TP; const int s = prompt ? (row & (SEQ - 1)) : ((row - TP) & 15); const int sb = (row - TP) >> 4;
#pragma unroll
        for (int g = 0; g < 4; ++g) {
            const int w = 2 << g, c = g * 512 + lane * 8;
            const f32x4 ga = *(const GAS f32x4*)(g0 + c), gb = *(const GAS f32x4*)(g0 + c + 4);
            const float gg[8] = {ga.x, ga.y, ga.z, ga.w, gb.x, gb.y, gb.z, gb.w};
            float acc[8], self[8];
#pragma unroll
            for (int e = 0; e < 8; ++e) { acc[e] = 0.f; self[e] = 0.f; }
            for (int k = 0; k < w; ++k) {
                const int sk = s - k;
                if (sk >= 0) { const v4u v = *(const GAS v4u*)(X + (size_t)(row - k) * DM + c); const float r = RS[row - k];
                    const float f[8] = {bflo(v.x), bfhi(v.x), bflo(v.y), bfhi(v.y), bflo(v.z), bfhi(v.z), bflo(v.w), bfhi(v.w)};
#pragma unroll
                    for (int e = 0; e < 8; ++e) { const float hv = f[e] * r * gg[e]; acc[e] += hv; if (k == 0) self[e] = hv; } }
                else if (!prompt) { const float* hp = hist + ((size_t)sb * 15 + (15 + sk)) * DM + c; const f32x4 u0 = *(const GAS f32x4*)hp, u1 = *(const GAS f32x4*)(hp + 4);
                    acc[0] += u0.x; acc[1] += u0.y; acc[2] += u0.z; acc[3] += u0.w; acc[4] += u1.x; acc[5] += u1.y; acc[6] += u1.z; acc[7] += u1.w; }
            }
            const float cnt = prompt ? (float)((s + 1) < w ? (s + 1) : w) : (float)w; const float ic = 1.0f / cnt;
            v4u o; o.x = pk2(acc[0] * ic - self[0], acc[1] * ic - self[1]); o.y = pk2(acc[2] * ic - self[2], acc[3] * ic - self[3]);
            o.z = pk2(acc[4] * ic - self[4], acc[5] * ic - self[5]); o.w = pk2(acc[6] * ic - self[6], acc[7] * ic - self[7]);
            *(GAS v4u*)(Dd + (size_t)row * DM + c) = o;
        }
    }
}

__device__ __forceinline__ void fix_phase(Frame& F, int L) {
    frame_lanes(F);
    const bf16* BF = (const bf16*)(F.ws + WS_BND); const bf16* BL = BF + (size_t)512 * 2 * NUP;
    const float* cw = inp(F, 18) + (size_t)L * 3 * NUP; const float* cb = inp(F, 19) + (size_t)L * NUP;
    bf16* act = (bf16*)(F.ws + WS_ACT);
    for (int idx = (F.vcu * NWAVES + F.wave) * 64 + F.lane; idx < 512 * 2 * 704; idx += F.G * NWAVES * 64) {
        const int cc = idx % 704, sj = idx / 704, s = sj >> 1, jr = sj & 1;
        const int jg = cc * 8, np = (jg >> 7) * 256 + (jg & 127);
        const bool seq0 = (s & 63) == 0;
        float u0[2][8], u1[2][8], u2[2][8];
#pragma unroll
        for (int gv = 0; gv < 2; ++gv) {
            const v4u zero = (v4u){0u, 0u, 0u, 0u};
            const v4u cur = *(const GAS v4u*)(BF + (size_t)(s * 2 + jr) * NUP + np + gv * 128);
            const v4u f0 = *(const GAS v4u*)(BF + (size_t)(s * 2) * NUP + np + gv * 128);
            const v4u l0 = seq0 ? zero : *(const GAS v4u*)(BL + (size_t)((s - 1) * 2) * NUP + np + gv * 128);
            const v4u l1 = seq0 ? zero : *(const GAS v4u*)(BL + (size_t)((s - 1) * 2 + 1) * NUP + np + gv * 128);
            const v4u p1 = jr ? f0 : l1, p2 = jr ? l1 : l0;
            const unsigned cu[4] = {cur.x, cur.y, cur.z, cur.w}, a1[4] = {p1.x, p1.y, p1.z, p1.w}, a2[4] = {p2.x, p2.y, p2.z, p2.w};
#pragma unroll
            for (int e = 0; e < 4; ++e) { u0[gv][2 * e] = bflo(cu[e]); u0[gv][2 * e + 1] = bfhi(cu[e]); u1[gv][2 * e] = bflo(a1[e]); u1[gv][2 * e + 1] = bfhi(a1[e]); u2[gv][2 * e] = bflo(a2[e]); u2[gv][2 * e + 1] = bfhi(a2[e]); }
        }
        float r[8];
#pragma unroll
        for (int e = 0; e < 8; ++e) {
            const int cg = jg + e, cv = DFF + jg + e;
            const GAS float* cwg = (const GAS float*)cw; const GAS float* cbg = (const GAS float*)cb;
            const float g = cbg[cg] + cwg[cg] * u2[0][e] + cwg[NUP + cg] * u1[0][e] + cwg[2 * NUP + cg] * u0[0][e];
            const float v = cbg[cv] + cwg[cv] * u2[1][e] + cwg[NUP + cv] * u1[1][e] + cwg[2 * NUP + cv] * u0[1][e];
            r[e] = pg8::silu_mul(g, v);
        }
        v4u o; o.x = pk2(r[0], r[1]); o.y = pk2(r[2], r[3]); o.z = pk2(r[4], r[5]); o.w = pk2(r[6], r[7]);
        *(GAS v4u*)(act + (size_t)(s * 64 + jr) * DFF + jg) = o;
    }
}

__device__ __forceinline__ void kr_copy(Frame& F) {
    frame_lanes(F);
    const bf16* KRB = (const bf16*)(F.ws + WS_KRB); bf16* K2 = (bf16*)(F.ws + WS_K2);
    for (int idx = (F.vcu * NWAVES + F.wave) * 64 + F.lane; idx < TP * 128; idx += F.G * NWAVES * 64) {
        const int tok = idx >> 7, h = (idx >> 3) & 15, ch = idx & 7;
        *(GAS v4u*)(K2 + (size_t)tok * 3072 + h * 192 + 128 + ch * 8) = *(const GAS v4u*)(KRB + (size_t)tok * 64 + ch * 8);
    }
}
__device__ __forceinline__ void attn_phase(Frame& F) {
    frame_lanes(F);
    const bf16* Q = (const bf16*)(F.ws + WS_Q); const bf16* K2 = (const bf16*)(F.ws + WS_K2); const bf16* V2 = (const bf16*)(F.ws + WS_V2); bf16* O = (bf16*)(F.ws + WS_HB);
    for (int pi = F.vcu; pi < 1024; pi += F.G) {
        const int bh = pi >> 3, s = pi & 7, b = bh >> 4, h = bh & 15;
#pragma unroll 1
        for (int half = 0; half < 2; ++half) {
            const int qb = half ? 15 - s : s;
            const size_t row0 = (size_t)b * SEQ;
            att::attn_unit(Q + (row0 + 256 * qb) * 3072 + h * 192, K2 + row0 * 3072 + h * 192, V2 + row0 * 2048 + h * 128,
                           O + (row0 + 256 * qb) * DM + h * 128, 4 * qb + 4, qb, (ATT_LAS char*)(F.lds + RING_OFF));
        }
    }
}

struct Args { const float* in[21]; float* out; unsigned char* ws; int ph_lo, ph_hi; };
constexpr int NPH = 1 + 4 * 16;
#ifndef PG8_ALIGN
#define PG8_ALIGN true
#endif
__global__ void __launch_bounds__(NWAVES * 64, 2) fwd_kernel(Args args) {
    extern __shared__ __attribute__((aligned(16))) unsigned char lds[];
    Frame F;
    F.lds = (LAS unsigned char*)lds;
    F.tid = threadIdx.x; F.lane = F.tid & 63; F.wave = __builtin_amdgcn_readfirstlane(F.tid >> 6);
    F.G = gridDim.x; { const int bx = blockIdx.x; F.vcu = (F.G % 8 == 0) ? (bx % 8) * (F.G / 8) + bx / 8 : bx; }
    F.out = args.out; F.ws = args.ws;
    unsigned* ctl = (unsigned*)(F.ws + WS_CTL);
    for (int u = F.tid; u < (LDS_BYTES - LDSCTL_OFF) / 4; u += NWAVES * 64) ((LAS unsigned*)(F.lds + LDSCTL_OFF))[u] = 0u;
    __syncthreads();
    if (F.tid == 0) {
#pragma unroll
        for (int i = 0; i < 21; ++i) ((LAS unsigned long long*)(F.lds + PTR_OFF))[i] = (unsigned long long)args.in[i];
    }
    __syncthreads();
    const int lo = args.ph_lo, hi = args.ph_hi;
    const bool one_launch = (hi - lo) > 1;
    XcdBarrier bar; bar.bar = ctl + CW_BAR; bar.x = 0; bar.st = nullptr;
    if (one_launch) bar = xcd_barrier_post(ctl + CW_BAR, (volatile LAS unsigned*)(F.lds + MISC_OFF) + 8);
#ifndef PH_MASK
#define PH_MASK 0x1ffffu
#endif
#define IN(k) (lo <= (k) && (k) < hi)
#define EN(p) (((PH_MASK) >> (p)) & 1u)
#ifndef DBL_MASK
#define DBL_MASK 0u
#endif
#define REPS(p) ((int)(((DBL_MASK) >> (p)) & 1u) + 1)
#define SEAM(k) do { if (IN((k) + 1)) { xcd_barrier(bar); if (REPS(17) > 1) xcd_barrier(bar); } } while (0)
    const int bid = (int)blockIdx.x;

    if (EN(16) && IN(0)) { for (int rep_ = 0; rep_ < REPS(16); ++rep_) { if (rep_) xcd_barrier(bar); p0_prologue(F); convert_ffn(F, 0); norm0_phase(F); } SEAM(0); }

    for (int L = 0; L < 4; ++L) {
        const int base = 1 + 16 * L, j = L >> 1;
        const float* ng = inp(F, 6) + (size_t)L * 4 * DM;
        if ((L & 1) == 0) {
            unsigned char* wb = F.ws + WS_W + j * W_MLA;
            if (EN(0) && IN(base + 0)) { for (int rep_ = 0; rep_ < REPS(0); ++rep_) { if (rep_) xcd_barrier(bar); frame_lanes(F); LAS unsigned char* ring = F.lds + RING_OFF;  pg8::SchedPlain S; S.init(130, 5, F.G, bid); S.A = (const char*)(F.ws + WS_XB); S.B = (const char*)(wb + WO_DQKV); S.lda = 2048; S.ldb = 2048; S.K = 2048;
                pg8::EpiF32 E{(float*)(F.ws + WS_MB), 1280}; pg8::gemm_phase<pg8::EpiF32, pg8::SchedPlain, PG8_ALIGN>(ring, S, E);  } SEAM(base + 0); }
            if (EN(1) && IN(base + 1)) { for (int rep_ = 0; rep_ < REPS(1); ++rep_) { if (rep_) xcd_barrier(bar); frame_lanes(F); LAS unsigned char* ring = F.lds + RING_OFF;  s1_phase(F, j);  } SEAM(base + 1); }
            if (EN(2) && IN(base + 2)) { for (int rep_ = 0; rep_ < REPS(2); ++rep_) { if (rep_) xcd_barrier(bar); frame_lanes(F); LAS unsigned char* ring = F.lds + RING_OFF;  pg8::SchedPlain S; S.init(130, 12, F.G, bid); S.A = (const char*)(F.ws + WS_CQ); S.B = (const char*)(wb + WO_UQ); S.lda = 512; S.ldb = 512; S.K = 512;
                pg8::EpiQRope E{(bf16*)(F.ws + WS_Q), (const float*)(F.ws + WS_ROPE), (const float*)(F.ws + WS_ROPE) + 4096 * 32};
                pg8::gemm_phase<pg8::EpiQRope, pg8::SchedPlain, PG8_ALIGN>(ring, S, E);  } SEAM(base + 2); }
            if (EN(3) && IN(base + 3)) { for (int rep_ = 0; rep_ < REPS(3); ++rep_) { if (rep_) xcd_barrier(bar); frame_lanes(F); LAS unsigned char* ring = F.lds + RING_OFF;  qlat_rope_copy(F);
                pg8::SchedQlat S; S.init(32, 2, F.G, bid); S.A = (const char*)(F.ws + WS_Q) + (size_t)TP * 3072 * 2; S.B = (const char*)(wb + WO_UK2); S.lda = 3072; S.ldb = 256; S.K = 256;
                pg8::EpiB<1> E{(bf16*)(F.ws + WS_QLAT), 640, nullptr}; pg8::gemm_phase<pg8::EpiB<1>, pg8::SchedQlat, PG8_ALIGN>(ring, S, E);  } SEAM(base + 3); }
            if (EN(4) && IN(base + 4)) { for (int rep_ = 0; rep_ < REPS(4); ++rep_) { if (rep_) xcd_barrier(bar); frame_lanes(F); LAS unsigned char* ring = F.lds + RING_OFF;  pg8::SchedBatch S; S.init(32, 9, F.G, bid); S.A = (const char*)(F.ws + WS_QLAT); S.B = (const char*)(F.ws + WS_KALL); S.lda = 640; S.ldb = 640; S.K = 640; S.b_pm = (size_t)2304 * 640 * 2;
                pg8::EpiF32 E{(float*)(F.ws + WS_S), 2304}; pg8::gemm_phase<pg8::EpiF32, pg8::SchedBatch, PG8_ALIGN>(ring, S, E);  } SEAM(base + 4); }
            if (EN(5) && IN(base + 5)) { for (int rep_ = 0; rep_ < REPS(5); ++rep_) { if (rep_) xcd_barrier(bar); frame_lanes(F); LAS unsigned char* ring = F.lds + RING_OFF;  softmax_phase(F);  } SEAM(base + 5); }
            if (EN(6) && IN(base + 6)) { for (int rep_ = 0; rep_ < REPS(6); ++rep_) { if (rep_) xcd_barrier(bar); frame_lanes(F); LAS unsigned char* ring = F.lds + RING_OFF;  pg8::SchedBatch S; S.init(32, 2, F.G, bid); S.A = (const char*)(F.ws + WS_P); S.B = (const char*)(F.ws + WS_VT); S.lda = 2304; S.ldb = 2304; S.K = 2304; S.b_pm = (size_t)512 * 2304 * 2;
                pg8::EpiB<2> E{(bf16*)(F.ws + WS_OL), 512, nullptr}; pg8::gemm_phase<pg8::EpiB<2>, pg8::SchedBatch, PG8_ALIGN>(ring, S, E);  } SEAM(base + 6); }
            if (EN(7) && IN(base + 7)) { for (int rep_ = 0; rep_ < REPS(7); ++rep_) { if (rep_) xcd_barrier(bar); frame_lanes(F); LAS unsigned char* ring = F.lds + RING_OFF;  pg8::SchedOV S; S.init(32, 1, F.G, bid); S.A = (const char*)(F.ws + WS_OL); S.B = (const char*)(wb + WO_UKV) + (size_t)2048 * 512 * 2; S.lda = 512; S.ldb = 512; S.K = 512;
                pg8::EpiB<3> E{(bf16*)(F.ws + WS_HB), 2048, nullptr}; pg8::gemm_phase<pg8::EpiB<3>, pg8::SchedOV, PG8_ALIGN>(ring, S, E);  } SEAM(base + 7); }
            if (EN(8) && IN(base + 8)) { for (int rep_ = 0; rep_ < REPS(8); ++rep_) { if (rep_) xcd_barrier(bar); frame_lanes(F); LAS unsigned char* ring = F.lds + RING_OFF;  pg8::SchedPlain S; S.init(128, 16, F.G, bid); S.A = (const char*)(F.ws + WS_CKVB); S.B = (const char*)(wb + WO_UKV); S.lda = 512; S.ldb = 512; S.K = 512;
                kr_copy(F); pg8::EpiKV E{(bf16*)(F.ws + WS_K2), (bf16*)(F.ws + WS_V2)}; pg8::gemm_phase<pg8::EpiKV, pg8::SchedPlain, PG8_ALIGN>(ring, S, E);  } SEAM(base + 8); }
            if (EN(9) && IN(base + 9)) { for (int rep_ = 0; rep_ < REPS(9); ++rep_) { if (rep_) xcd_barrier(bar); frame_lanes(F); LAS unsigned char* ring = F.lds + RING_OFF;  attn_phase(F);  } SEAM(base + 9); }
            if (EN(10) && IN(base + 10)) { for (int rep_ = 0; rep_ < REPS(10); ++rep_) { if (rep_) xcd_barrier(bar); frame_lanes(F); LAS unsigned char* ring = F.lds + RING_OFF;  pg8::SchedPlain S; S.init(128, 8, F.G, bid); S.A = (const char*)(F.ws + WS_HB); S.B = (const char*)(wb + WO_O); S.lda = 2048; S.ldb = 2048; S.K = 2048;
                pg8::EpiB<0> E{(bf16*)(F.ws + WS_MB), 2048, nullptr}; pg8::gemm_phase<pg8::EpiB<0>, pg8::SchedPlain, PG8_ALIGN>(ring, S, E);
                { pg8::SchedSplit S2; S2.init(2 * 4, 8, F.G, bid); S2.A = (const char*)(F.ws + WS_HB) + (size_t)TP * 2048 * 2; S2.B = (const char*)(wb + WO_O); S2.lda = 2048; S2.ldb = 2048; S2.K = 512;
                  pg8::EpiSlab E2{(float*)(F.ws + WS_SLAB)}; pg8::gemm_phase<pg8::EpiSlab, pg8::SchedSplit, PG8_ALIGN>(ring, S2, E2); }  } SEAM(base + 10); }
        } else {
            if (EN(9) && IN(base + 9)) { for (int rep_ = 0; rep_ < REPS(9); ++rep_) { if (rep_) xcd_barrier(bar); frame_lanes(F); LAS unsigned char* ring = F.lds + RING_OFF;  pool_d_phase(F, j, ng);  } SEAM(base + 9); }
            if (EN(10) && IN(base + 10)) { for (int rep_ = 0; rep_ < REPS(10); ++rep_) { if (rep_) xcd_barrier(bar); frame_lanes(F); LAS unsigned char* ring = F.lds + RING_OFF;  pg8::SchedPool S; S.init(130, 8, F.G, bid); S.A = (const char*)(F.ws + WS_ACT); S.B = (const char*)(F.ws + WS_WPOOL + (size_t)j * 2 * MiB); S.lda = 2048; S.ldb = 512; S.K = 512;
                pg8::EpiB<0> E{(bf16*)(F.ws + WS_MB), 2048, inp(F, 16) + (size_t)j * DM}; pg8::gemm_phase<pg8::EpiB<0>, pg8::SchedPool, PG8_ALIGN>(ring, S, E);  } SEAM(base + 10); }
        }
        unsigned char* wf = F.ws + WS_WFFN;
        if (EN(11) && IN(base + 11)) { for (int rep_ = 0; rep_ < REPS(11); ++rep_) { if (rep_) xcd_barrier(bar); frame_lanes(F); LAS unsigned char* ring = F.lds + RING_OFF;  const int nsb = (L & 1) ? 0 : 4; const bool dry = rep_ + 1 < REPS(11); norm_phase<false, false>(F, (const bf16*)(F.ws + WS_MB), (const float*)(F.ws + WS_SLAB), nsb, ng + DM, nullptr, nullptr, nullptr, false, dry);  } SEAM(base + 11); }
        if (EN(12) && IN(base + 12)) { for (int rep_ = 0; rep_ < REPS(12); ++rep_) { if (rep_) xcd_barrier(bar); frame_lanes(F); LAS unsigned char* ring = F.lds + RING_OFF;  pg8::SchedPlain S; S.init(130, 44, F.G, bid); S.A = (const char*)(F.ws + WS_XB); S.B = (const char*)(wf + WO_UP); S.lda = 2048; S.ldb = 2048; S.K = 2048;
            pg8::EpiUp E{(bf16*)(F.ws + WS_ACT), (bf16*)(F.ws + WS_BND), (bf16*)(F.ws + WS_BND) + (size_t)512 * 2 * NUP, inp(F, 18) + (size_t)L * 3 * NUP, inp(F, 19) + (size_t)L * NUP,
                         inp(F, 5) + (size_t)L * 32 * 2 * NUP, F.out + O_CONV_P + (size_t)L * 8 * 2 * NUP, F.out + O_CONV_S + (size_t)L * 32 * 2 * NUP, (const float*)(F.ws + WS_RS)};
            pg8::gemm_phase<pg8::EpiUp, pg8::SchedPlain, PG8_ALIGN>(ring, S, E);  } SEAM(base + 12); }
        if (EN(13) && IN(base + 13)) { for (int rep_ = 0; rep_ < REPS(13); ++rep_) { if (rep_) xcd_barrier(bar); frame_lanes(F); LAS unsigned char* ring = F.lds + RING_OFF;  fix_phase(F, L);  } SEAM(base + 13); }
        if (EN(14) && IN(base + 14)) { for (int rep_ = 0; rep_ < REPS(14); ++rep_) { if (rep_) xcd_barrier(bar); frame_lanes(F); LAS unsigned char* ring = F.lds + RING_OFF;  pg8::SchedPlain S; S.init(128, 8, F.G, bid); S.A = (const char*)(F.ws + WS_ACT); S.B = (const char*)(wf + WO_DOWN); S.lda = DFF; S.ldb = DFF; S.K = DFF;
            pg8::EpiB<0> E{(bf16*)(F.ws + WS_MB), 2048, nullptr}; pg8::gemm_phase<pg8::EpiB<0>, pg8::SchedPlain, PG8_ALIGN>(ring, S, E);
            { pg8::SchedSplit S2; S2.init(2 * 11, 8, F.G, bid); S2.A = (const char*)(F.ws + WS_ACT) + (size_t)TP * DFF * 2; S2.B = (const char*)(wf + WO_DOWN); S2.lda = DFF; S2.ldb = DFF; S2.K = 512;
              pg8::EpiSlab E2{(float*)(F.ws + WS_SLAB)}; pg8::gemm_phase<pg8::EpiSlab, pg8::SchedSplit, PG8_ALIGN>(ring, S2, E2); }  } SEAM(base + 14); }
        if (EN(15) && IN(base + 15)) {
            const bool poison = one_launch && xb_ld(ctl + CW_BAR + XB_TMO) != 0u;
            frame_lanes(F);
            if (L < 3) convert_ffn(F, L + 1);
            const float* slab = (const float*)(F.ws + WS_SLAB);
            if (L == 3) norm_phase<true, false>(F, (const bf16*)(F.ws + WS_MB), slab, 11, ng + 3 * DM, nullptr, nullptr, nullptr, poison);
            else if ((L & 1) == 0) norm_phase<false, true>(F, (const bf16*)(F.ws + WS_MB), slab, 11, ng + 3 * DM, ng + 4 * DM, F.out + O_POOL_P + (size_t)j * 8 * 15 * DM, F.out + O_POOL_S + (size_t)j * 32 * 15 * DM, false);
            else norm_phase<false, false>(F, (const bf16*)(F.ws + WS_MB), slab, 11, ng + 3 * DM, nullptr, nullptr, nullptr, false);
            if (L < 3) SEAM(base + 15);
        }
    }
#undef IN
#undef SEAM
}

#ifndef MK_PER_PHASE
#define MK_PER_PHASE 0
#endif
extern "C" void kernel_launch(void* const* d_in, const int* in_sizes, int n_in, void* d_out, int out_size, void* d_ws, size_t ws_size, hipStream_t stream) {
    static int grid = 0;
    if (grid == 0) {
        if (n_in != 21 || (size_t)out_size != O_END || ws_size < WS_END) { fprintf(stderr, "kernel_launch: unexpected problem shape (n_in %d, out %d, ws %zu < %zu); nothing launched\n", n_in, out_size, ws_size, (size_t)WS_END); grid = -1; return; }
        int dev = 0, cus = 0, per_cu = 0;
        if (hipGetDevice(&dev) != hipSuccess || hipDeviceGetAttribute(&cus, hipDeviceAttributeMultiprocessorCount, dev) != hipSuccess) { grid = -1; return; }
        if (hipFuncSetAttribute((const void*)fwd_kernel, hipFuncAttributeMaxDynamicSharedMemorySize, LDS_BYTES) != hipSuccess) { fprintf(stderr, "kernel_launch: hipFuncSetAttribute failed\n"); grid = -1; return; }
        if (hipOccupancyMaxActiveBlocksPerMultiprocessor(&per_cu, (const void*)fwd_kernel, NWAVES * 64, LDS_BYTES) != hipSuccess || per_cu < 1) { fprintf(stderr, "kernel_launch: occupancy query says %d blocks per CU\n", per_cu); }
        (void)hipGetLastError();
        grid = cus;
    }
    if (grid < 0) return;
    (void)hipMemsetAsync((char*)d_ws + WS_CTL, 0, CTL_ZERO_BYTES, stream);
    Args a{};
    for (int i = 0; i < 21; ++i) a.in[i] = (const float*)d_in[i];
    a.out = (float*)d_out; a.ws = (unsigned char*)d_ws;
#if MK_PER_PHASE
    for (int p = 0; p < NPH; ++p) {
        if (p >= 1) { const int L = (p - 1) >> 4, q = (p - 1) & 15; if ((L & 1) && q < 9) continue; }
        a.ph_lo = p; a.ph_hi = p + 1;
        hipLaunchKernelGGL(fwd_kernel, dim3(grid), dim3(NWAVES * 64), LDS_BYTES, stream, a);
    }
#else
    a.ph_lo = 0; a.ph_hi = NPH;
    hipLaunchKernelGGL(fwd_kernel, dim3(grid), dim3(NWAVES * 64), LDS_BYTES, stream, a);
#endif
}
```

Before: 13.46 ms.

## Read shared rope key directly in attention; drop per-head K copy and EpiKV

The prompt-path KV up-projection now writes K_nope and V into one plain row-major buffer through the generic epilogue, and the separate kr_copy step that broadcast the shared rotary key into every head's K slot is removed. The attention kernel instead loads K, V and the shared 64-wide rope key through buffer loads into registers, then writes them to LDS with double buffering and explicit barriers, replacing the async global-to-LDS DMA and its triple-buffered V. Part of Q is staged in LDS to free registers. The sample-path latent pack now writes its row-major copy from the transpose routine instead of a separate pass. This removes redundant writes and reads of replicated rope keys, but loses the async DMA overlap and adds more block-wide syncs.

```diff
diff --git a/kernel.hip b/kernel.hip
--- a/kernel.hip
+++ b/kernel.hip
@@ -124,26 +124,6 @@
                     if (MODE == 3 && bj != ((u.pm >> 1) & 1)) continue;
                     f32x4 v0 = acc[ai][bj][m][0], v1 = acc[ai][bj][m][1];
                     if (MODE == 0) { v0 = v0 * sv[bj][0]; v1 = v1 * sv[bj][1]; }
-                    u32x4 w; w.x = cvt_pk_bf16(v0[0], v0[1]); w.y = cvt_pk_bf16(v0[2], v0[3]); w.z = cvt_pk_bf16(v1[0], v1[1]); w.w = cvt_pk_bf16(v1[2], v1[3]);
-                    *(PG8_GAS u32x4*)p = w;
-                }
-            }
-    }
-};
-struct EpiKV {
-    static constexpr bool PERM = true, APERM = false, AFTER_DRAIN = false;
-    bf16_t* K2; bf16_t* V2;
-    __device__ __forceinline__ void operator()(const f32x4 (&acc)[2][2][4][2], const Unit& u, int wr, int wc, int fr, int fq) const {
-#pragma unroll
-        for (int ai = 0; ai < 2; ++ai)
-#pragma unroll
-            for (int m = 0; m < 4; ++m) {
-                const size_t t = (size_t)u.pm * BM + ai * HALF + wr * 64 + m * 16 + fr;
-#pragma unroll
-                for (int bj = 0; bj < 2; ++bj) {
-                    const int d = wc * 32 + 8 * fq;
-                    bf16_t* p = u.pn < 8 ? K2 + t * 3072 + (2 * u.pn + bj) * 192 + d : V2 + t * 2048 + (u.pn - 8) * BM + bj * HALF + d;
-                    const f32x4 v0 = acc[ai][bj][m][0], v1 = acc[ai][bj][m][1];
                     u32x4 w; w.x = cvt_pk_bf16(v0[0], v0[1]); w.y = cvt_pk_bf16(v0[2], v0[3]); w.z = cvt_pk_bf16(v1[0], v1[1]); w.w = cvt_pk_bf16(v1[2], v1[3]);
                     *(PG8_GAS u32x4*)p = w;
                 }
@@ -345,8 +325,8 @@
 constexpr int NW = 8, QBLK = 32, KVBLK = 64;
 constexpr float SCALE = 0.07216878364870322f;
 constexpr float THR = 8.f;
-constexpr int LDQ = 3072, LDK = 3072, LDV = 2048, LDO = 2048;
-constexpr int SHM_V = KVBLK * 128 * 2, SHM_K = KVBLK * 192 * 2, OFF_K = 0, OFF_V = 2 * SHM_K, OFF_WS = OFF_V + 3 * SHM_V, SHM_ATTN = OFF_WS + NW * 64 * 4;
+constexpr int LDQ = 3072, LDKV = 4096, LDKR = 64, LDO = 2048;
+constexpr int SHM_V = KVBLK * 128 * 2, SHM_K = KVBLK * 192 * 2, SHM_QR0 = 2 * SHM_V + 2 * SHM_K + NW * 64 * 4, SHM_ATTN = SHM_QR0 + NW * 4 * 64 * 16;
 #define KSWZ(row, colB) ((row) * 384 + ((colB) ^ (((row) & 7) << 4)))
 #define SBAR() __builtin_amdgcn_sched_barrier(0)
 __device__ __forceinline__ int crow(int r, int hi) { return (r & 3) + 8 * (r >> 2) + 4 * hi; }
@@ -398,17 +378,15 @@
   PK4(p0, 0, pa0); PK4(p0, 8, pa1); PK4(p1, 0, pa2); PK4(p1, 8, pa3);
 #undef PK4
 }
-__device__ __forceinline__ void qkt(f32x16& p0, f32x16& p1, const ATT_LAS char* Ks, const bf16x8* qr, int r32, int hi) {
+__device__ __forceinline__ void qkt(f32x16& p0, f32x16& p1, const ATT_LAS char* Ks, const bf16x8* qr, const ATT_LAS char* qrl, int r32, int hi) {
   p0 = f32x16{}; p1 = f32x16{};
-  bf16x8 ka = *reinterpret_cast<const ATT_LAS bf16x8*>(Ks + KSWZ(r32, hi * 16)), kb = *reinterpret_cast<const ATT_LAS bf16x8*>(Ks + KSWZ(32 + r32, hi * 16));
-#pragma unroll
-  for (int d0 = 0; d0 < 12; ++d0) {
-    bf16x8 na = ka, nb = kb;
-    if (d0 < 11) { const int cb = ((d0 + 1) * 16 + hi * 8) * 2;
-      na = *reinterpret_cast<const ATT_LAS bf16x8*>(Ks + KSWZ(r32, cb)); nb = *reinterpret_cast<const ATT_LAS bf16x8*>(Ks + KSWZ(32 + r32, cb)); }
-    p0 = __builtin_amdgcn_mfma_f32_32x32x16_bf16(ka, qr[d0], p0, 0, 0, 0);
-    p1 = __builtin_amdgcn_mfma_f32_32x32x16_bf16(kb, qr[d0], p1, 0, 0, 0);
-    ka = na; kb = nb; }
+#pragma unroll
+  for (int d0 = 0; d0 < 12; ++d0) { const int cb = (d0 * 16 + hi * 8) * 2;
+    bf16x8 b0 = *reinterpret_cast<const ATT_LAS bf16x8*>(Ks + KSWZ(r32, cb));
+    bf16x8 b1 = *reinterpret_cast<const ATT_LAS bf16x8*>(Ks + KSWZ(32 + r32, cb));
+    const bf16x8 q = d0 < 8 ? qr[d0 < 8 ? d0 : 0] : *reinterpret_cast<const ATT_LAS bf16x8*>(qrl + (d0 - 8) * 1024);
+    p0 = __builtin_amdgcn_mfma_f32_32x32x16_bf16(b0, q, p0, 0, 0, 0);
+    p1 = __builtin_amdgcn_mfma_f32_32x32x16_bf16(b1, q, p1, 0, 0, 0); }
 }
 __device__ __forceinline__ int v_st(int k, int c) { const int kk = (k & ~0xC) | ((k & 4) << 1) | ((k & 8) >> 1); return ((kk >> 3) * 4 + (c >> 5)) * 512 + ((kk & 7) * 32 + (c & 31)) * 2; }
 __device__ __forceinline__ int v_rd_base(int lane) { return ((lane & 3) << 3) | (((lane >> 2) & 3) << 6) | (((lane >> 4) & 1) << 5) | (((lane >> 5) & 1) << 8); }
@@ -431,61 +409,64 @@
   pv_one<0>(o[0], vb, pa0, pa1, pa2, pa3); pv_one<1>(o[1], vb, pa0, pa1, pa2, pa3); pv_one<2>(o[2], vb, pa0, pa1, pa2, pa3); pv_one<3>(o[3], vb, pa0, pa1, pa2, pa3);
 }
 
-__device__ __forceinline__ void attn_unit(const bf16* __restrict__ Qb, const bf16* __restrict__ Kh, const bf16* __restrict__ Vh,
+__device__ __forceinline__ void attn_unit(const bf16* __restrict__ Qb, const bf16* __restrict__ Kh, const bf16* __restrict__ Vh, const bf16* __restrict__ KRh,
                                           bf16* __restrict__ Ob, int NT, int qb, ATT_LAS char* lds) {
   int tid_ = threadIdx.x; asm volatile("" : "+v"(tid_));
   const int tid = tid_, wid = __builtin_amdgcn_readfirstlane(tid >> 6), lane = tid & 63, r32 = lane & 31, hi = lane >> 5;
   const int lim = 4 * qb + (wid >> 1);
-  ATT_LAS char* K_lds = lds + OFF_K; ATT_LAS char* V_lds = lds + OFF_V;
-  ATT_LAS float* ws = (ATT_LAS float*)(lds + OFF_WS) + wid * 64; ATT_LAS float* li_l = ws; ATT_LAS float* al_l = ws + 32;
-  unsigned ko[3], vo[2];
-#pragma unroll
-  for (int i = 0; i < 3; ++i) { const int s = i * 512 + tid, row = s / 24, cs = s - row * 24, c = (cs & ~7) | ((cs ^ row) & 7); ko[i] = (unsigned)(row * (LDK * 2) + c * 16); }
-#pragma unroll
-  for (int i = 0; i < 2; ++i) { const int B = (i * 512 + tid) * 16, sub = B >> 9, within = B & 511, kk = (sub >> 2) * 8 + (within >> 6), k = (kk & ~0xC) | ((kk & 4) << 1) | ((kk & 8) >> 1), col = (sub & 3) * 32 + ((within & 63) >> 1);
-    vo[i] = (unsigned)(k * (LDV * 2) + col * 2); }
-  const int ldsw = wid * 1024;
-#define DMA(t, vs) do { const char* kt_ = (const char*)Kh + (size_t)(t) * (KVBLK * LDK * 2); const char* vt_ = (const char*)Vh + (size_t)(t) * (KVBLK * LDV * 2); \
-    ATT_LAS char* kd_ = K_lds + ((t) & 1) * SHM_K + ldsw; ATT_LAS char* vd_ = V_lds + (vs) * SHM_V + ldsw; \
-    _Pragma("unroll") for (int i_ = 0; i_ < 3; ++i_) __builtin_amdgcn_global_load_lds((const __attribute__((address_space(1))) unsigned*)(kt_ + ko[i_]), (ATT_LAS unsigned*)(kd_ + i_ * 8192), 16, 0, 0); \
-    _Pragma("unroll") for (int i_ = 0; i_ < 2; ++i_) __builtin_amdgcn_global_load_lds((const __attribute__((address_space(1))) unsigned*)(vt_ + vo[i_]), (ATT_LAS unsigned*)(vd_ + i_ * 8192), 16, 0, 0); } while (0)
-#define WAITBAR() do { asm volatile("s_waitcnt vmcnt(0)" ::: "memory"); __builtin_amdgcn_s_barrier(); asm volatile("" ::: "memory"); } while (0)
+  ATT_LAS char* V_lds = lds; ATT_LAS char* K_lds = lds + 2 * SHM_V;
+  ATT_LAS float* ws = (ATT_LAS float*)(lds + 2 * SHM_V + 2 * SHM_K) + wid * 64; ATT_LAS float* li_l = ws; ATT_LAS float* al_l = ws + 32;
+  float m_reg = -1e30f, l_reg = 0; f32x16 o[4] = {}; bf16x8 qr[8];
+  ATT_LAS char* qrl = lds + SHM_QR0 + wid * 4096 + lane * 16;
+  const bf16* Qw = Qb + (long)(wid * QBLK + r32) * LDQ + hi * 8;
+#pragma unroll
+  for (int d0 = 0; d0 < 8; ++d0) qr[d0] = ld8(Qw + d0 * 16);
+#pragma unroll
+  for (int d0 = 8; d0 < 12; ++d0) *reinterpret_cast<ATT_LAS bf16x8*>(qrl + (d0 - 8) * 1024) = ld8(Qw + d0 * 16);
+  const int sr = tid >> 4, sc = (tid & 15) * 8, vst0 = v_st(sr, sc), vst1 = v_st(32 + sr, sc);
+  const int kr_row = tid >> 3, kr_c = (tid & 7) * 8;
+  const int vb0 = (int)(unsigned)(unsigned long)V_lds + v_rd_base(lane);
+  const __amdgpu_buffer_rsrc_t rsK = mk_rsrc(Kh), rsV = mk_rsrc(Vh), rsR = mk_rsrc(KRh);
+  const unsigned vo0 = (unsigned)(sr * LDKV + sc) * 2u, vo1 = (unsigned)((32 + sr) * LDKV + sc) * 2u, vor = (unsigned)(kr_row * LDKR + kr_c) * 2u;
+  struct { bf16x8 vs0, vs1, ks0, ks1, kr; } sr_[1];
+#define SLOAD(i, k0) do { const int so_ = (k0) * (LDKV * 2), sr2_ = (k0) * (LDKR * 2); \
+    sr_[i].vs0 = __builtin_bit_cast(bf16x8, __builtin_amdgcn_raw_buffer_load_b128(rsV, (int)vo0, so_, 0)); sr_[i].vs1 = __builtin_bit_cast(bf16x8, __builtin_amdgcn_raw_buffer_load_b128(rsV, (int)vo1, so_, 0)); \
+    sr_[i].ks0 = __builtin_bit_cast(bf16x8, __builtin_amdgcn_raw_buffer_load_b128(rsK, (int)vo0, so_, 0)); sr_[i].ks1 = __builtin_bit_cast(bf16x8, __builtin_amdgcn_raw_buffer_load_b128(rsK, (int)vo1, so_, 0)); \
+    sr_[i].kr = __builtin_bit_cast(bf16x8, __builtin_amdgcn_raw_buffer_load_b128(rsR, (int)vor, sr2_, 0)); } while (0)
+#define SWRITE(b, i) do { *(ATT_LAS bf16x8*)(V_lds + (b) * SHM_V + vst0) = sr_[i].vs0;          \
+    *(ATT_LAS bf16x8*)(V_lds + (b) * SHM_V + vst1) = sr_[i].vs1; const int kc = sc * 2;               \
+    *(ATT_LAS bf16x8*)(K_lds + (b) * SHM_K + KSWZ(sr, kc)) = sr_[i].ks0;                       \
+    *(ATT_LAS bf16x8*)(K_lds + (b) * SHM_K + KSWZ(32 + sr, kc)) = sr_[i].ks1;                  \
+    *(ATT_LAS bf16x8*)(K_lds + (b) * SHM_K + KSWZ(kr_row, 256 + kr_c * 2)) = sr_[i].kr; } while (0)
+#define SWAIT() asm volatile("s_waitcnt vmcnt(0)" ::: "memory")
 #define RESC(a) do { if (__any((a) < 1.f)) { if (hi == 0) al_l[r32] = (a); asm volatile("s_waitcnt lgkmcnt(0)" ::: "memory"); \
     _Pragma("unroll") for (int d = 0; d < 4; ++d) _Pragma("unroll") for (int r = 0; r < 16; ++r) o[d][r] *= al_l[crow(r, hi)]; } } while (0)
-  DMA(0, 0);
-  float m_reg = -1e30f, l_reg = 0; f32x16 o[4] = {}; bf16x8 qr[12];
-  const bf16* Qw = Qb + (long)(wid * QBLK + r32) * LDQ + hi * 8;
-#pragma unroll
-  for (int d0 = 0; d0 < 12; ++d0) qr[d0] = ld8(Qw + d0 * 16);
-  const int vb0 = (int)(unsigned)(unsigned long)V_lds + v_rd_base(lane);
   f32x16 pA0, pA1, pB0, pB1; float mnA, mnB, alA, alB; bf16x8 pa0, pa1, pa2, pa3;
-  WAITBAR();
-#pragma unroll
-  for (int d0 = 0; d0 < 12; ++d0) asm volatile("" : "+v"(qr[d0]));
-  DMA(1, 1);
-  qkt(pA0, pA1, K_lds, qr, r32, hi); partialSM(pA0, pA1, m_reg, mnA, alA, false);
-  int vsn = 2, vsp = 0;
+  constexpr int SE = 0, SO = 0;
+  SLOAD(SE, 0); asm volatile("s_waitcnt vmcnt(0)" ::: "memory"); SWRITE(0, SE); __syncthreads();
+  qkt(pA0, pA1, K_lds, qr, qrl, r32, hi); partialSM(pA0, pA1, m_reg, mnA, alA, false);
+  SLOAD(SO, KVBLK);
+  SWAIT(); SWRITE(1, SO); __syncthreads();
   for (int j = 1; j + 1 < NT; j += 2) {
-    WAITBAR();
-    DMA(j + 1, vsn); vsn = vsn == 2 ? 0 : vsn + 1;
-    SBAR(); qkt(pB0, pB1, K_lds + SHM_K, qr, r32, hi);
+    SBAR(); qkt(pB0, pB1, K_lds + SHM_K, qr, qrl, r32, hi);
     finishSM(pA0, pA1, alA, l_reg, pa0, pa1, pa2, pa3); SBAR();
-    pv_d0(o, vb0 + vsp * SHM_V, pa0, pa1, pa2, pa3); vsp = vsp == 2 ? 0 : vsp + 1; partialSM(pB0, pB1, m_reg, mnB, alB, j > lim);
-    RESC(alB);
-    WAITBAR();
-    DMA(j + 2, vsn); vsn = vsn == 2 ? 0 : vsn + 1;
-    SBAR(); qkt(pA0, pA1, K_lds, qr, r32, hi);
+    SLOAD(SO, (j + 1) * KVBLK); SBAR();
+    pv_d0(o, vb0, pa0, pa1, pa2, pa3); partialSM(pB0, pB1, m_reg, mnB, alB, j > lim);
+    __syncthreads(); SWAIT(); SWRITE(0, SE);
+    RESC(alB); __syncthreads();
+    SBAR(); qkt(pA0, pA1, K_lds, qr, qrl, r32, hi);
     finishSM(pB0, pB1, alB, l_reg, pa0, pa1, pa2, pa3); SBAR();
-    pv_d0(o, vb0 + vsp * SHM_V, pa0, pa1, pa2, pa3); vsp = vsp == 2 ? 0 : vsp + 1; partialSM(pA0, pA1, m_reg, mnA, alA, j + 1 > lim);
-    RESC(alA);
+    SLOAD(SE, (j + 2) * KVBLK); SBAR();
+    pv_d0(o, vb0 + SHM_V, pa0, pa1, pa2, pa3); partialSM(pA0, pA1, m_reg, mnA, alA, j + 1 > lim);
+    __syncthreads(); SWAIT(); SWRITE(1, SO);
+    RESC(alA); __syncthreads();
   }
-  WAITBAR();
-  SBAR(); qkt(pB0, pB1, K_lds + SHM_K, qr, r32, hi);
+  SBAR(); qkt(pB0, pB1, K_lds + SHM_K, qr, qrl, r32, hi);
   finishSM(pA0, pA1, alA, l_reg, pa0, pa1, pa2, pa3); SBAR();
-  pv_d0(o, vb0 + vsp * SHM_V, pa0, pa1, pa2, pa3); vsp = vsp == 2 ? 0 : vsp + 1; partialSM(pB0, pB1, m_reg, mnB, alB, NT - 1 > lim);
-  RESC(alB);
+  pv_d0(o, vb0, pa0, pa1, pa2, pa3); partialSM(pB0, pB1, m_reg, mnB, alB, NT - 1 > lim);
+  __syncthreads(); RESC(alB);
   finishSM(pB0, pB1, alB, l_reg, pa0, pa1, pa2, pa3); SBAR();
-  pv_d0(o, vb0 + vsp * SHM_V, pa0, pa1, pa2, pa3);
+  pv_d0(o, vb0 + SHM_V, pa0, pa1, pa2, pa3);
   if (hi == 0) li_l[r32] = l_reg; asm volatile("s_waitcnt lgkmcnt(0)" ::: "memory");
   float rli[16];
 #pragma unroll
@@ -495,9 +476,10 @@
   for (int r = 0; r < 16; ++r) { const int orow = crow(r, hi);
 #pragma unroll
     for (int d0 = 0; d0 < 4; ++d0) { const float v = o[d0][r] * rli[r]; unsigned u = __float_as_uint(v); u = (u + 0x7fffu + ((u >> 16) & 1u)) >> 16; ((__attribute__((address_space(1))) bf16*)Ow)[(long)orow * LDO + d0 * 32 + r32] = (bf16)u; } }
-  asm volatile("s_waitcnt lgkmcnt(0)" ::: "memory"); __builtin_amdgcn_s_barrier(); asm volatile("" ::: "memory");
-#undef DMA
-#undef WAITBAR
+  __syncthreads();
+#undef SLOAD
+#undef SWRITE
+#undef SWAIT
 #undef RESC
 }
 #undef KSWZ
@@ -528,11 +510,11 @@
 constexpr size_t WS_SLAB = WS_XB + 130 * MiB;
 constexpr size_t WS_BIG = WS_SLAB + 44 * MiB;
 constexpr size_t WS_ACT = WS_BIG;
-constexpr size_t WS_Q = WS_BIG, WS_CQ = WS_BIG + 196 * MiB, WS_CKVB = WS_BIG + 229 * MiB, WS_KRB = WS_BIG + 261 * MiB, WS_K2 = WS_BIG + 265 * MiB, WS_V2 = WS_K2 + 192 * MiB;
-constexpr size_t WS_KALL = WS_K2, WS_VT = WS_K2 + 90 * MiB, WS_QLAT = WS_K2 + 162 * MiB, WS_OL = WS_K2 + 172 * MiB;
-constexpr size_t WS_END = WS_V2 + 128 * MiB;
-static_assert(WS_HB == 121 * MiB && WS_END == 1184 * MiB, "ws map");
-static_assert((size_t)T * 1280 * 4 <= 174 * MiB && (size_t)T * 5632 * 2 <= WS_END - WS_BIG && (size_t)T * 3072 * 2 + 4096 <= 196 * MiB && (size_t)11 * 512 * 2048 * 4 <= 44 * MiB && WS_OL + 8 * MiB <= WS_V2, "ws aliases");
+constexpr size_t WS_Q = WS_BIG, WS_CQ = WS_BIG + 196 * MiB, WS_CKVB = WS_BIG + 229 * MiB, WS_KRB = WS_BIG + 261 * MiB, WS_KV = WS_BIG + 265 * MiB;
+constexpr size_t WS_KALL = WS_KV, WS_VT = WS_KV + 90 * MiB, WS_QLAT = WS_KV + 162 * MiB, WS_OL = WS_KV + 172 * MiB;
+constexpr size_t WS_END = WS_KV + 256 * MiB;
+static_assert(WS_HB == 121 * MiB && WS_END == 1120 * MiB, "ws map");
+static_assert((size_t)T * 1280 * 4 <= 174 * MiB && (size_t)T * 5632 * 2 <= WS_END - WS_BIG && (size_t)T * 3072 * 2 + 4096 <= 196 * MiB && (size_t)11 * 512 * 2048 * 4 <= 44 * MiB, "ws aliases");
 constexpr int CW_BAR = 4096;
 
 #define GAS __attribute__((address_space(1)))
@@ -651,7 +633,7 @@
     if (map == 2) { const int h = n / 192, d = n - h * 192; if (d < 128) return n; const int i = d - 128; return h * 192 + 128 + (i < 32 ? 2 * i : 2 * (i - 32) + 1); }
     return row_off + n;
 }
-__device__ __forceinline__ void transpose_item(const float* W, int ldw, bf16* WT, int ldt, int map, int row_off, int kb, int nb, LAS float* scr, int lane, const float* ks = nullptr) {
+__device__ __forceinline__ void transpose_item(const float* W, int ldw, bf16* WT, int ldt, int map, int row_off, int kb, int nb, LAS float* scr, int lane, const float* ks = nullptr, bf16* RM = nullptr, int ldr = 0) {
     const int k0 = 64 * kb, n0 = 32 * nb;
 #pragma unroll
     for (int i = 0; i < 8; ++i) { const int kk = 8 * i + (lane >> 3), c4 = (lane & 7) * 4; f32x4 v = *(const GAS f32x4*)(W + (size_t)(k0 + kk) * ldw + n0 + c4);
@@ -663,6 +645,12 @@
     for (int j = 0; j < 4; ++j) { const int n = (lane >> 3) + 8 * j; const LAS float* s = scr + (8 * c) * 33 + n;
         v4u o; o.x = pk2(s[0 * 33], s[1 * 33]); o.y = pk2(s[2 * 33], s[3 * 33]); o.z = pk2(s[4 * 33], s[5 * 33]); o.w = pk2(s[6 * 33], s[7 * 33]);
         *(GAS v4u*)(WT + (size_t)dest_row(map, row_off, n0 + n) * ldt + k0 + 8 * c) = o; }
+    if (RM) {
+        const LAS float* s = scr + lane * 33;
+#pragma unroll
+        for (int q = 0; q < 4; ++q) { v4u o; o.x = pk2(s[8 * q], s[8 * q + 1]); o.y = pk2(s[8 * q + 2], s[8 * q + 3]); o.z = pk2(s[8 * q + 4], s[8 * q + 5]); o.w = pk2(s[8 * q + 6], s[8 * q + 7]);
+            *(GAS v4u*)(RM + (size_t)(k0 + lane) * ldr + n0 + 8 * q) = o; }
+    }
     LDS_WAIT(); asm volatile("" ::: "memory");
 }
 
@@ -844,9 +832,6 @@
     for (int r = gw; r < 32 * 2304; r += NGW) {
         const int b = r / 2304, key = r - b * 2304; GAS unsigned* dst = (GAS unsigned*)(KALL + (size_t)r * 640);
         if (key < 2048) {
-            const float* s = cck + ((size_t)b * 2048 + key) * 512;
-#pragma unroll
-            for (int i = 0; i < 2; ++i) { const f32x4 v = *(const GAS f32x4*)(s + (lane + 64 * i) * 4); v2u w; w.x = pk2(v.x, v.y); w.y = pk2(v.z, v.w); *(GAS v2u*)(dst + (lane + 64 * i) * 2) = w; }
             const float kr = ((const GAS float*)ckr)[((size_t)b * 2048 + key) * 64 + lane]; const float kh = shx(kr, 32, lane);
             if (lane < 32) dst[256 + lane] = pk2(kr, kh); else dst[288 + lane - 32] = 0u;
         } else if (key >= 2064) {
@@ -856,7 +841,7 @@
     }
     { LAS float* scr = (LAS float*)(F.lds + RING_OFF + F.wave * 16384);
       for (int it = gw; it < 32 * 512; it += NGW) { const int b = it >> 9, r = it & 511;
-          transpose_item(cck + (size_t)b * 2048 * 512, 512, VT + (size_t)b * 512 * 2304, 2304, 0, 0, r >> 4, r & 15, scr, lane); }
+          transpose_item(cck + (size_t)b * 2048 * 512, 512, VT + (size_t)b * 512 * 2304, 2304, 0, 0, r >> 4, r & 15, scr, lane, nullptr, KALL + (size_t)b * 2304 * 640, 640); }
       for (int r = gw; r < 32 * 512; r += NGW) { GAS unsigned* dst = (GAS unsigned*)(VT + (size_t)r * 2304 + 2064); dst[lane] = 0u; if (lane < 56) dst[64 + lane] = 0u; }
     }
 }
@@ -963,24 +948,16 @@
     }
 }
 
-__device__ __forceinline__ void kr_copy(Frame& F) {
-    frame_lanes(F);
-    const bf16* KRB = (const bf16*)(F.ws + WS_KRB); bf16* K2 = (bf16*)(F.ws + WS_K2);
-    for (int idx = (F.vcu * NWAVES + F.wave) * 64 + F.lane; idx < TP * 128; idx += F.G * NWAVES * 64) {
-        const int tok = idx >> 7, h = (idx >> 3) & 15, ch = idx & 7;
-        *(GAS v4u*)(K2 + (size_t)tok * 3072 + h * 192 + 128 + ch * 8) = *(const GAS v4u*)(KRB + (size_t)tok * 64 + ch * 8);
-    }
-}
 __device__ __forceinline__ void attn_phase(Frame& F) {
     frame_lanes(F);
-    const bf16* Q = (const bf16*)(F.ws + WS_Q); const bf16* K2 = (const bf16*)(F.ws + WS_K2); const bf16* V2 = (const bf16*)(F.ws + WS_V2); bf16* O = (bf16*)(F.ws + WS_HB);
+    const bf16* Q = (const bf16*)(F.ws + WS_Q); const bf16* KV = (const bf16*)(F.ws + WS_KV); const bf16* KRB = (const bf16*)(F.ws + WS_KRB); bf16* O = (bf16*)(F.ws + WS_HB);
     for (int pi = F.vcu; pi < 1024; pi += F.G) {
         const int bh = pi >> 3, s = pi & 7, b = bh >> 4, h = bh & 15;
 #pragma unroll 1
         for (int half = 0; half < 2; ++half) {
             const int qb = half ? 15 - s : s;
             const size_t row0 = (size_t)b * SEQ;
-            att::attn_unit(Q + (row0 + 256 * qb) * 3072 + h * 192, K2 + row0 * 3072 + h * 192, V2 + row0 * 2048 + h * 128,
+            att::attn_unit(Q + (row0 + 256 * qb) * 3072 + h * 192, KV + row0 * 4096 + h * 128, KV + row0 * 4096 + 2048 + h * 128, KRB + row0 * 64,
                            O + (row0 + 256 * qb) * DM + h * 128, 4 * qb + 4, qb, (ATT_LAS char*)(F.lds + RING_OFF));
         }
     }
@@ -1046,7 +1023,7 @@
             if (EN(7) && IN(base + 7)) { for (int rep_ = 0; rep_ < REPS(7); ++rep_) { if (rep_) xcd_barrier(bar); frame_lanes(F); LAS unsigned char* ring = F.lds + RING_OFF;  pg8::SchedOV S; S.init(32, 1, F.G, bid); S.A = (const char*)(F.ws + WS_OL); S.B = (const char*)(wb + WO_UKV) + (size_t)2048 * 512 * 2; S.lda = 512; S.ldb = 512; S.K = 512;
                 pg8::EpiB<3> E{(bf16*)(F.ws + WS_HB), 2048, nullptr}; pg8::gemm_phase<pg8::EpiB<3>, pg8::SchedOV, PG8_ALIGN>(ring, S, E);  } SEAM(base + 7); }
             if (EN(8) && IN(base + 8)) { for (int rep_ = 0; rep_ < REPS(8); ++rep_) { if (rep_) xcd_barrier(bar); frame_lanes(F); LAS unsigned char* ring = F.lds + RING_OFF;  pg8::SchedPlain S; S.init(128, 16, F.G, bid); S.A = (const char*)(F.ws + WS_CKVB); S.B = (const char*)(wb + WO_UKV); S.lda = 512; S.ldb = 512; S.K = 512;
-                kr_copy(F); pg8::EpiKV E{(bf16*)(F.ws + WS_K2), (bf16*)(F.ws + WS_V2)}; pg8::gemm_phase<pg8::EpiKV, pg8::SchedPlain, PG8_ALIGN>(ring, S, E);  } SEAM(base + 8); }
+                pg8::EpiB<0> E{(bf16*)(F.ws + WS_KV), 4096, nullptr}; pg8::gemm_phase<pg8::EpiB<0>, pg8::SchedPlain, PG8_ALIGN>(ring, S, E);  } SEAM(base + 8); }
             if (EN(9) && IN(base + 9)) { for (int rep_ = 0; rep_ < REPS(9); ++rep_) { if (rep_) xcd_barrier(bar); frame_lanes(F); LAS unsigned char* ring = F.lds + RING_OFF;  attn_phase(F);  } SEAM(base + 9); }
             if (EN(10) && IN(base + 10)) { for (int rep_ = 0; rep_ < REPS(10); ++rep_) { if (rep_) xcd_barrier(bar); frame_lanes(F); LAS unsigned char* ring = F.lds + RING_OFF;  pg8::SchedPlain S; S.init(128, 8, F.G, bid); S.A = (const char*)(F.ws + WS_HB); S.B = (const char*)(wb + WO_O); S.lda = 2048; S.ldb = 2048; S.K = 2048;
                 pg8::EpiB<0> E{(bf16*)(F.ws + WS_MB), 2048, nullptr}; pg8::gemm_phase<pg8::EpiB<0>, pg8::SchedPlain, PG8_ALIGN>(ring, S, E);
```

Result: no change. 13.36 ms (-0.8%).
